# Optimization experiments

Hardware: AMD Instinct MI355X
Metric: run time of the kernel (lower is better)

Reference implementation:

```python
"""Two-layer hybrid decoder trunk with parallel gated token mixers.

Each layer: x += W_o( sum_b sigmoid(gate_b(h)) * P_b(mixer_b(h)) ), h = RMSNorm(x), then x += SwiGLU(RMSNorm(x)).
Mixers (all causal, all fed by ONE combined input projection of h):
  A: RWKV-7 time mixing (data-dependent decay, generalised delta-rule matrix state)
  B: multi-scale causal pooling (windows 2/4/8/16, mean minus self, per-group linear, per-channel scale)
  C: short gated convolution  B * conv3(C * u)
  D: sliding-window (128) grouped-query attention with per-head sinks, QK-norm and rotary
Inputs:  x (BATCH, SEQ, D_MODEL) float32, positions (BATCH, SEQ) int32, stacked per-layer weights.
Output:  (BATCH, SEQ, D_MODEL).
"""
import jax, jax.numpy as jnp
from jax import lax

D_MODEL = 1024
BATCH = 16
SEQ = 4096
DEPTH = 2

RW_HEADS = 8
RW_HEAD_DIM = 64
RW_W = RW_HEADS * RW_HEAD_DIM
DECAY_LORA = 64
ICLR_LORA = 64
GATE_LORA = 128
LNX_EPS = 64e-5
RW_COLS = 3 * RW_W + DECAY_LORA + ICLR_LORA + GATE_LORA
POOL_GROUPS = 4
POOL_W = 512
POOL_GW = POOL_W // POOL_GROUPS
POOL_WINDOWS = (2, 4, 8, 16)
POOL_MAXW = 16
CONV_W = 512
CONV_K = 3
ATT_HQ = 8
ATT_HKV = 2
ATT_G = ATT_HQ // ATT_HKV
ATT_HD = 64
ATT_WINDOW = 128
ATT_BLOCK = 128
ROPE_THETA = 10000.0
ATT_COLS = (ATT_HQ + 2 * ATT_HKV) * ATT_HD
N_BRANCH = 4
GATE_COLS = N_BRANCH * D_MODEL
IN_COLS = RW_COLS + POOL_W + 3 * CONV_W + ATT_COLS + GATE_COLS
IN_SPLITS = (RW_COLS, RW_COLS + POOL_W, RW_COLS + POOL_W + 3 * CONV_W, RW_COLS + POOL_W + 3 * CONV_W + ATT_COLS)
D_FF = ((8 * D_MODEL // 3 + 255) // 256) * 256
NORM_EPS = 1e-6


def rms_norm(x, g):
    xf = x.astype(jnp.float32)
    y = xf * lax.rsqrt(jnp.mean(xf * xf, axis=-1, keepdims=True) + NORM_EPS)
    return (y * g.astype(jnp.float32)).astype(x.dtype)


def token_shift(u):
    return jnp.pad(u, ((0, 0), (1, 0), (0, 0)))[:, :-1]


def wkv7_scan(r, decay, k, v, kk, a):
    b, s, h, n = r.shape

    def step(state, inp):
        r_t, w_t, k_t, v_t, kk_t, a_t = inp
        s_kk = jnp.einsum('bhij,bhj->bhi', state, kk_t)
        state = (state * w_t[:, :, None, :]
                 - s_kk[..., None] * (kk_t * a_t)[:, :, None, :]
                 + v_t[..., None] * k_t[:, :, None, :])
        y_t = jnp.einsum('bhij,bhj->bhi', state, r_t)
        return state, y_t

    xs = tuple(jnp.moveaxis(t, 1, 0) for t in (r, decay, k, v, kk, a))
    state0 = jnp.zeros((b, h, n, n), jnp.float32)
    _, ys = lax.scan(step, state0, xs)
    return jnp.moveaxis(ys, 0, 1)


def rwkv7_mixer(p, mu, w_decay_up, w0, a_up, a0, g_up, k_k, k_a, r_k, lnx_g, lnx_b):
    dt = p.dtype
    b, s, _ = p.shape
    p = p.astype(jnp.float32)
    p = p + (token_shift(p) - p) * mu.astype(jnp.float32)
    r, k, v, wd, ad, gd = jnp.split(
        p, [RW_W, 2 * RW_W, 3 * RW_W, 3 * RW_W + DECAY_LORA, 3 * RW_W + DECAY_LORA + ICLR_LORA], axis=-1)
    w = -jax.nn.softplus(-(w0 + jnp.tanh(wd) @ w_decay_up)) - 0.5
    decay = jnp.exp(-jnp.exp(w))
    a = jax.nn.sigmoid(a0 + ad @ a_up)
    g = jax.nn.sigmoid(gd) @ g_up
    heads = lambda t: t.reshape(b, s, RW_HEADS, RW_HEAD_DIM)
    kk = heads(k * k_k)
    kk = kk / jnp.maximum(jnp.sqrt(jnp.sum(kk * kk, axis=-1, keepdims=True)), 1e-12)
    k = k * (1.0 + (a - 1.0) * k_a)
    rh, kh, vh, ah = heads(r), heads(k), heads(v), heads(a)
    y = wkv7_scan(rh, heads(decay), kh, vh, kk, ah)
    mean = jnp.mean(y, axis=-1, keepdims=True)
    var = jnp.mean(jnp.square(y - mean), axis=-1, keepdims=True)
    y = ((y - mean) * lax.rsqrt(var + LNX_EPS)).reshape(b, s, RW_W) * lnx_g + lnx_b
    bonus = jnp.sum(rh * kh * r_k.astype(jnp.float32), axis=-1, keepdims=True) * vh
    y = y + bonus.reshape(b, s, RW_W)
    return (y * g).astype(dt)


def pool_mixer(u, pool_w, pool_scale):
    dt = u.dtype
    b, s, _ = u.shape
    uf = u.astype(jnp.float32)
    cs = jnp.cumsum(uf, axis=1)
    cs_pad = jnp.pad(cs, ((0, 0), (POOL_MAXW, 0), (0, 0)))
    t = jnp.arange(s)
    outs = []
    for gi, win in enumerate(POOL_WINDOWS):
        sl = slice(gi * POOL_GW, (gi + 1) * POOL_GW)
        lag = cs_pad[:, POOL_MAXW - win:POOL_MAXW - win + s, sl]
        count = jnp.minimum(t + 1, win).astype(jnp.float32)[None, :, None]
        outs.append((cs[..., sl] - lag) / count - uf[..., sl])
    z = jnp.stack(outs, axis=2)
    z = jnp.einsum('bsgc,gcd->bsgd', z, pool_w.astype(jnp.float32)).reshape(b, s, POOL_W)
    return (z * pool_scale.astype(jnp.float32)).astype(dt)


def causal_depthwise_conv(u, w):
    c = u.shape[-1]
    return lax.conv_general_dilated(
        u, w[:, None, :].astype(u.dtype), window_strides=(1,), padding=[(CONV_K - 1, 0)],
        dimension_numbers=('NWC', 'WIO', 'NWC'), feature_group_count=c)


def short_conv_mixer(p, conv_w):
    b_gate, c_gate, u = jnp.split(p, [CONV_W, 2 * CONV_W], axis=-1)
    return b_gate * causal_depthwise_conv(c_gate * u, conv_w)


def rope(x, positions):
    half = x.shape[-1] // 2
    inv = ROPE_THETA ** (-jnp.arange(half, dtype=jnp.float32) * 2.0 / x.shape[-1])
    ang = positions.astype(jnp.float32)[..., None] * inv
    cos, sin = jnp.cos(ang)[:, :, None, :], jnp.sin(ang)[:, :, None, :]
    x1, x2 = x[..., :half], x[..., half:]
    return jnp.concatenate([x1 * cos - x2 * sin, x2 * cos + x1 * sin], axis=-1)


def swa_sink_attention(p, positions, q_norm_g, k_norm_g, sinks):
    dt = p.dtype
    b, s, _ = p.shape
    q, k, v = jnp.split(p, [ATT_HQ * ATT_HD, (ATT_HQ + ATT_HKV) * ATT_HD], axis=-1)
    q = rope(rms_norm(q.reshape(b, s, ATT_HQ, ATT_HD), q_norm_g).astype(jnp.float32), positions)
    k = rope(rms_norm(k.reshape(b, s, ATT_HKV, ATT_HD), k_norm_g).astype(jnp.float32), positions)
    v = v.reshape(b, s, ATT_HKV, ATT_HD).astype(jnp.float32)
    nb = s // ATT_BLOCK
    qb = q.reshape(b, nb, ATT_BLOCK, ATT_HKV, ATT_G, ATT_HD)

    def with_prev(t):
        t = t.reshape(b, nb, ATT_BLOCK, ATT_HKV, ATT_HD)
        prev = jnp.pad(t, ((0, 0), (1, 0), (0, 0), (0, 0), (0, 0)))[:, :-1]
        return jnp.concatenate([prev, t], axis=2)

    kc, vc = with_prev(k), with_prev(v)
    scores = jnp.einsum('bnqkgd,bnjkd->bnkgqj', qb, kc) * (ATT_HD ** -0.5)
    qi = jnp.arange(ATT_BLOCK)[:, None] + ATT_BLOCK
    kj = jnp.arange(2 * ATT_BLOCK)[None, :]
    dist = qi - kj
    band = (dist >= 0) & (dist < ATT_WINDOW)
    has_prev = (jnp.arange(nb)[:, None, None] > 0) | (kj >= ATT_BLOCK)[None]
    mask = band[None] & has_prev
    scores = jnp.where(mask[None, :, None, None], scores, -jnp.inf)
    sink = sinks.astype(jnp.float32).reshape(ATT_HKV, ATT_G)[None, None, :, :, None, None]
    m = jnp.maximum(jnp.max(scores, axis=-1, keepdims=True), sink)
    e = jnp.exp(scores - m)
    probs = e / (jnp.sum(e, axis=-1, keepdims=True) + jnp.exp(sink - m))
    o = jnp.einsum('bnkgqj,bnjkd->bnqkgd', probs, vc).reshape(b, s, ATT_HQ * ATT_HD)
    return o.astype(dt)


def setup_inputs(seed: int = 0) -> dict:
    key = jax.random.key(seed)
    ks = jax.random.split(key, 32)
    f32 = jnp.float32
    nrm = lambda i, shape, scale: jax.random.normal(ks[i], shape, f32) * scale
    L = DEPTH
    x = jax.random.normal(ks[0], (BATCH, SEQ, D_MODEL), f32)
    offset = jax.random.randint(ks[1], (BATCH, 1), 0, 1024, dtype=jnp.int32)
    positions = offset + jnp.arange(SEQ, dtype=jnp.int32)[None, :]
    return {
        'x': x,
        'positions': positions,
        'norm1_g': 1.0 + nrm(2, (L, D_MODEL), 0.02),
        'w_in': nrm(3, (L, D_MODEL, IN_COLS), D_MODEL ** -0.5),
        'shift_mu': jax.random.uniform(ks[4], (L, RW_COLS), f32),
        'w_decay_up': nrm(5, (L, DECAY_LORA, RW_W), 0.1 * DECAY_LORA ** -0.5),
        'w0': jax.random.uniform(ks[6], (L, RW_W), f32, -5.0, -0.5),
        'a_up': nrm(7, (L, ICLR_LORA, RW_W), ICLR_LORA ** -0.5),
        'a0': nrm(8, (L, RW_W), 0.1),
        'g_up': nrm(9, (L, GATE_LORA, RW_W), GATE_LORA ** -0.5),
        'k_k': 0.85 + nrm(10, (L, RW_W), 0.05),
        'k_a': 1.0 + nrm(11, (L, RW_W), 0.05),
        'r_k': nrm(12, (L, RW_HEADS, RW_HEAD_DIM), 0.1),
        'lnx_g': 1.0 + nrm(13, (L, RW_W), 0.02),
        'lnx_b': nrm(14, (L, RW_W), 0.02),
        'w_rwkv_out': nrm(15, (L, RW_W, D_MODEL), RW_W ** -0.5),
        'pool_w': nrm(16, (L, POOL_GROUPS, POOL_GW, POOL_GW), POOL_GW ** -0.5),
        'pool_scale': 1.0 + nrm(17, (L, POOL_W), 0.1),
        'w_pool_out': nrm(18, (L, POOL_W, D_MODEL), POOL_W ** -0.5),
        'conv_w': nrm(19, (L, CONV_K, CONV_W), CONV_K ** -0.5),
        'w_conv_out': nrm(20, (L, CONV_W, D_MODEL), CONV_W ** -0.5),
        'q_norm_g': 1.0 + nrm(21, (L, ATT_HD), 0.02),
        'k_norm_g': 1.0 + nrm(22, (L, ATT_HD), 0.02),
        'sinks': nrm(23, (L, ATT_HQ), 1.0),
        'w_attn_out': nrm(24, (L, ATT_HQ * ATT_HD, D_MODEL), (ATT_HQ * ATT_HD) ** -0.5),
        'w_o': nrm(25, (L, D_MODEL, D_MODEL), D_MODEL ** -0.5),
        'norm2_g': 1.0 + nrm(26, (L, D_MODEL), 0.02),
        'w_ffn_gate': nrm(27, (L, D_MODEL, D_FF), D_MODEL ** -0.5),
        'w_ffn_up': nrm(28, (L, D_MODEL, D_FF), D_MODEL ** -0.5),
        'w_ffn_down': nrm(29, (L, D_FF, D_MODEL), D_FF ** -0.5),
    }


def reference(x, positions, norm1_g, w_in, shift_mu, w_decay_up, w0, a_up, a0, g_up, k_k, k_a, r_k,
              lnx_g, lnx_b, w_rwkv_out, pool_w, pool_scale, w_pool_out, conv_w, w_conv_out,
              q_norm_g, k_norm_g, sinks, w_attn_out, w_o, norm2_g, w_ffn_gate, w_ffn_up, w_ffn_down):
    b, s, d = x.shape
    for i in range(DEPTH):
        h = rms_norm(x, norm1_g[i])
        p = h @ w_in[i]
        p_rw, p_pool, p_conv, p_att, p_gate = jnp.split(p, IN_SPLITS, axis=-1)
        y_a = rwkv7_mixer(p_rw, shift_mu[i], w_decay_up[i], w0[i], a_up[i], a0[i], g_up[i],
                          k_k[i], k_a[i], r_k[i], lnx_g[i], lnx_b[i]) @ w_rwkv_out[i]
        y_b = pool_mixer(p_pool, pool_w[i], pool_scale[i]) @ w_pool_out[i]
        y_c = short_conv_mixer(p_conv, conv_w[i]) @ w_conv_out[i]
        y_d = swa_sink_attention(p_att, positions, q_norm_g[i], k_norm_g[i], sinks[i]) @ w_attn_out[i]
        gates = jax.nn.sigmoid(p_gate.astype(jnp.float32)).reshape(b, s, N_BRANCH, d).astype(x.dtype)
        mixed = (gates[:, :, 0] * y_a + gates[:, :, 1] * y_b
                 + gates[:, :, 2] * y_c + gates[:, :, 3] * y_d)
        x = x + mixed @ w_o[i]
        h = rms_norm(x, norm2_g[i])
        x = x + (jax.nn.silu(h @ w_ffn_gate[i]) * (h @ w_ffn_up[i])) @ w_ffn_down[i]
    return x
```

## Files before the change

### kernel.hip

```cpp
#include <hip/hip_runtime.h>
#include <hip/hip_cooperative_groups.h>
#include <cstdio>
#include <cstdint>
namespace cg = cooperative_groups;

#define LAS __attribute__((address_space(3)))
typedef unsigned short bf16_t;
typedef short bf16x8 __attribute__((ext_vector_type(8)));
typedef float f32x4 __attribute__((ext_vector_type(4)));
typedef float f32x2 __attribute__((ext_vector_type(2)));
typedef unsigned u32x4 __attribute__((ext_vector_type(4)));
typedef unsigned u32x2 __attribute__((ext_vector_type(2)));

constexpr int MTOK = 65536, SEQ = 4096, DM = 1024, NL = 2;
constexpr int RWC = 1792, INC = 8704, DFF = 2816;
constexpr int NTHR = 512;
constexpr size_t MiB = 1u << 20;
constexpr size_t OW_IN = 0, OW_LORA = 8912896, OW_BR = OW_LORA + 393216, OW_O = OW_BR + 2097152, OW_GU = OW_O + 1048576, OW_D = OW_GU + 5767168, LW_ELEMS = OW_D + 2883584;
constexpr size_t WS_W = 0, WS_BONUS = 82 * MiB, WS_ROPE = 84 * MiB, WS_H = 92 * MiB, WS_M3 = 220 * MiB, WS_PRW = 412 * MiB, WS_PPOOL = 636 * MiB,
                 WS_PCONV = 700 * MiB, WS_PATT = 892 * MiB, WS_ALORA = 988 * MiB, WS_END = 1020 * MiB;
constexpr size_t WS_LORA = 636 * MiB, WS_YRAW = 828 * MiB, WS_MA = 892 * MiB, WS_GSCR = 956 * MiB, WS_MIXED = 412 * MiB, WS_ACT = 220 * MiB;
static_assert(2 * LW_ELEMS * 2 <= WS_BONUS, "weights fit");
constexpr int LDS_BYTES = 147456;

struct Params { const void* in[30]; float* out; unsigned char* ws; int ph_lo, ph_hi; };

__device__ __forceinline__ unsigned cvt_pk_bf16(float lo, float hi) { unsigned r; asm volatile("v_cvt_pk_bf16_f32 %0, %1, %2" : "=v"(r) : "v"(lo), "v"(hi)); return r; }
__device__ __forceinline__ void unpack8(const u32x4 w, float (&f)[8]) {
    f[0] = __uint_as_float(w.x << 16); f[1] = __uint_as_float(w.x & 0xffff0000u); f[2] = __uint_as_float(w.y << 16); f[3] = __uint_as_float(w.y & 0xffff0000u);
    f[4] = __uint_as_float(w.z << 16); f[5] = __uint_as_float(w.z & 0xffff0000u); f[6] = __uint_as_float(w.w << 16); f[7] = __uint_as_float(w.w & 0xffff0000u);
}
__device__ __forceinline__ u32x4 pack8(const float (&f)[8]) { u32x4 w; w.x = cvt_pk_bf16(f[0], f[1]); w.y = cvt_pk_bf16(f[2], f[3]); w.z = cvt_pk_bf16(f[4], f[5]); w.w = cvt_pk_bf16(f[6], f[7]); return w; }
__device__ __forceinline__ u32x4 ld16(const bf16_t* p) { return *(const u32x4*)p; }
__device__ __forceinline__ void ld8f(const float* p, float (&f)[8]) { const f32x4 a = *(const f32x4*)p, b = *(const f32x4*)(p + 4); f[0] = a.x; f[1] = a.y; f[2] = a.z; f[3] = a.w; f[4] = b.x; f[5] = b.y; f[6] = b.z; f[7] = b.w; }
__device__ __forceinline__ float sigmoidf_(float x) { return 1.0f / (1.0f + __expf(-x)); }
__device__ __forceinline__ int tid_() { int t = threadIdx.x; asm volatile("" : "+v"(t)); return t; }
__device__ __forceinline__ int bid_() { int b = blockIdx.x; asm volatile("" : "+s"(b)); return b; }
__device__ __forceinline__ float dpp_sum8(float v) {
    v += __builtin_bit_cast(float, __builtin_amdgcn_mov_dpp(__builtin_bit_cast(int, v), 0xB1, 0xF, 0xF, true));
    v += __builtin_bit_cast(float, __builtin_amdgcn_mov_dpp(__builtin_bit_cast(int, v), 0x4E, 0xF, 0xF, true));
    v += __builtin_bit_cast(float, __builtin_amdgcn_mov_dpp(__builtin_bit_cast(int, v), 0x141, 0xF, 0xF, true));
    return v;
}

namespace pg {
constexpr int BM = 256, BK = 64, HALF = 128, HTB = HALF * BK * 2, NXCD = 8, WGM = 8;
__device__ __forceinline__ int lds_byte(int r, int c) { const int st = (r >> 4) * 2 + (c >> 5), rr = r & 15, cc = c & 31, ob = rr * 64 + cc * 2; return st * 1024 + (ob ^ (((ob >> 9) & 1) << 5)); }
__device__ __forceinline__ void stage_rc(int b, int& R, int& C) { const int st = b / 1024, sb = b % 1024, swz = sb ^ (((sb >> 9) & 1) << 5); R = (st >> 1) * 16 + swz / 64; C = (st & 1) * 32 + (swz % 64) / 2; }
__device__ __forceinline__ int perm32(int rho) { const int n = rho >> 4, i = rho & 15; return 8 * (i >> 2) + 4 * n + (i & 3); }

struct GUnit { const char* A; const char* B; unsigned lda2, ldb2; int nt, pm, pn, aux; };

__device__ __forceinline__ bool tile_order(int i, int G, int c, int nM, int nN, int& pm, int& pn) {
    const int nwg = nM * nN; const long L = (long)i * G + c; if (L >= nwg) return false;
    int wgid = (int)L; { const int q = nwg / NXCD, r = nwg % NXCD, xcd = wgid % NXCD, off = wgid / NXCD; wgid = (xcd < r ? xcd * (q + 1) : r * (q + 1) + (xcd - r) * q) + off; }
    const int nig = WGM * nN, gid = wgid / nig, fm = gid * WGM, gsz = (nM - fm) < WGM ? (nM - fm) : WGM;
    pm = fm + ((wgid % nig) % gsz); pn = (wgid % nig) / gsz; return true;
}
struct DenseSched {
    const char* A; const char* B; unsigned lda2, ldb2; int nt, nM, nN, G, c;
    __device__ __forceinline__ bool next(int i, GUnit& u) const {
        int pm, pn; if (!tile_order(i, G, c, nM, nN, pm, pn)) return false;
        u.A = A + (size_t)pm * 256 * lda2; u.B = B + (size_t)pn * 256 * ldb2; u.lda2 = lda2; u.ldb2 = ldb2; u.nt = nt; u.pm = pm; u.pn = pn; u.aux = 0; return true;
    }
};
struct BRSched {
    const char* H; const char* WIN; const char* MA; const char* M3; const char* WBR; int G, c;
    __device__ __forceinline__ bool next(int i, GUnit& u) const {
        int pm, pn; if (!tile_order(i >> 3, G, c, 256, 4, pm, pn)) return false;
        const int sub = i & 7, b = sub >> 1;
        if ((sub & 1) == 0) { u.A = H + (size_t)pm * 256 * 2048; u.lda2 = 2048; u.B = WIN + (size_t)(4608 + b * 1024 + pn * 256) * 2048; u.ldb2 = 2048; u.nt = 16; }
        else { if (b == 0) { u.A = MA + (size_t)pm * 256 * 1024; u.lda2 = 1024; } else { u.A = M3 + (size_t)(b - 1) * 1024 + (size_t)pm * 256 * 3072; u.lda2 = 3072; }
               u.B = WBR + (size_t)b * (1024 * 512 * 2) + (size_t)pn * 256 * 1024; u.ldb2 = 1024; u.nt = 8; }
        u.pm = pm; u.pn = pn; u.aux = sub; return true;
    }
};

template <class Epi, class Sched>
__device__ __forceinline__ void gemm_phase(LAS unsigned char* lds, const Sched& S, const Epi& E) {
    const int tid = tid_(), wid = __builtin_amdgcn_readfirstlane(tid >> 6), lane = tid & 63, wr = wid >> 2, wc = wid & 3, fr = lane & 15, fq = lane >> 4;
    const size_t kstep = (size_t)(BK * 2);
    const unsigned ldsw = (unsigned)wid * 1024u;
    const int aoff = lds_byte(wr * 64 + fr, fq * 8), boff = lds_byte(wc * 32 + fr, fq * 8);
#define PG_SA(b, h) (((b) * 2 + (h)) * HTB)
#define PG_SB(b, h) ((4 + (b) * 2 + (h)) * HTB)
#define PG_STAGE(bufoff, gbase, voff, ld2) do { \
        __builtin_amdgcn_global_load_lds((const unsigned*)((const char*)(gbase) + (voff)), (LAS unsigned*)(lds + (bufoff) + ldsw), 16, 0, 0); \
        __builtin_amdgcn_global_load_lds((const unsigned*)((const char*)(gbase) + (size_t)64 * (ld2) + (voff)), (LAS unsigned*)(lds + (bufoff) + ldsw + 8192), 16, 0, 0); } while (0)
#define PG_LDA(dst, b, h) do { _Pragma("unroll") for (int m = 0; m < 4; ++m) _Pragma("unroll") for (int k = 0; k < 2; ++k) dst[m][k] = *(const LAS bf16x8*)(lds + PG_SA(b, h) + aoff + m * 2048 + k * 1024); } while (0)
#define PG_LDB(dst, b, h) do { _Pragma("unroll") for (int n = 0; n < 2; ++n) _Pragma("unroll") for (int k = 0; k < 2; ++k) dst[n][k] = *(const LAS bf16x8*)(lds + PG_SB(b, h) + boff + n * 2048 + k * 1024); } while (0)
#define PG_MMA(ai, bj, At, Bt) do { __builtin_amdgcn_s_setprio(1); _Pragma("unroll") for (int m = 0; m < 4; ++m) _Pragma("unroll") for (int n = 0; n < 2; ++n) _Pragma("unroll") for (int k = 0; k < 2; ++k) \
        acc[ai][bj][m][n] = __builtin_amdgcn_mfma_f32_16x16x32_bf16(Bt[n][k], At[m][k], acc[ai][bj][m][n], 0, 0, 0); __builtin_amdgcn_s_setprio(0); } while (0)
#define PG_WAIT_V(n) asm volatile("s_waitcnt vmcnt(" #n ")" ::: "memory")
#define PG_WAIT_L(n) asm volatile("s_waitcnt lgkmcnt(" #n ")" ::: "memory")
#define PG_BAR __builtin_amdgcn_s_barrier()
#define PG_SCHED __builtin_amdgcn_sched_barrier(0)
#define PG_BODY(a1, vA1, la1, a2, b2, vA2, vB2, la2, lb2) do { \
            const size_t hA1 = (size_t)128 * (la1), hA2 = (size_t)128 * (la2), hB2 = (size_t)128 * (lb2); \
            const char* a3 = (a2) + kstep; const char* b3 = (b2) + kstep; \
            PG_LDB(B0, 0, 0); PG_LDB(B1, 0, 1); PG_SCHED; PG_LDA(At, 0, 0); PG_STAGE(PG_SA(1, 1), (a1) + hA1, vA1, la1); \
            PG_WAIT_V(8); PG_WAIT_L(0); PG_BAR; PG_MMA(0, 0, At, B0); PG_MMA(0, 1, At, B1); PG_BAR; PG_SCHED; \
            PG_LDA(At, 0, 1); PG_STAGE(PG_SB(0, 0), (b2), vB2, lb2); PG_STAGE(PG_SB(0, 1), (b2) + hB2, vB2, lb2); PG_STAGE(PG_SA(0, 0), (a2), vA2, la2); \
            PG_WAIT_V(8); PG_WAIT_L(0); PG_BAR; PG_MMA(1, 0, At, B0); PG_MMA(1, 1, At, B1); PG_BAR; PG_SCHED; \
            PG_LDB(B0, 1, 0); PG_LDB(B1, 1, 1); PG_SCHED; PG_LDA(At, 1, 0); PG_STAGE(PG_SA(0, 1), (a2) + hA2, vA2, la2); \
            PG_WAIT_V(8); PG_WAIT_L(0); PG_BAR; PG_MMA(0, 0, At, B0); PG_MMA(0, 1, At, B1); PG_BAR; PG_SCHED; \
            PG_LDA(At, 1, 1); PG_STAGE(PG_SB(1, 0), b3, vB2, lb2); PG_STAGE(PG_SB(1, 1), b3 + hB2, vB2, lb2); PG_STAGE(PG_SA(1, 0), a3, vA2, la2); \
            PG_WAIT_V(8); PG_WAIT_L(0); PG_BAR; PG_MMA(1, 0, At, B0); PG_MMA(1, 1, At, B1); PG_BAR; PG_SCHED; } while (0)
    GUnit cur, nxt; int ui = 0;
    if (!S.next(0, cur)) return;
    f32x4 acc[2][2][4][2];
#pragma unroll
    for (int a = 0; a < 2; ++a)
#pragma unroll
        for (int b = 0; b < 2; ++b)
#pragma unroll
            for (int m = 0; m < 4; ++m)
#pragma unroll
                for (int n = 0; n < 2; ++n) acc[a][b][m][n] = (f32x4){0.f, 0.f, 0.f, 0.f};
    bf16x8 At[4][2], B0[2][2], B1[2][2];
    unsigned vAc, vBc;
    { int R0, C0; stage_rc(tid * 16, R0, C0); const int Rb0 = (R0 & ~31) + perm32(R0 & 31); vAc = (unsigned)R0 * cur.lda2 + (unsigned)C0 * 2u; vBc = (unsigned)Rb0 * cur.ldb2 + (unsigned)C0 * 2u; }
    {
        const char* cA = cur.A; const char* cB = cur.B; const size_t hA = (size_t)128 * cur.lda2, hB = (size_t)128 * cur.ldb2;
        PG_STAGE(PG_SB(0, 0), cB, vBc, cur.ldb2); PG_STAGE(PG_SB(0, 1), cB + hB, vBc, cur.ldb2); PG_STAGE(PG_SA(0, 0), cA, vAc, cur.lda2); PG_STAGE(PG_SA(0, 1), cA + hA, vAc, cur.lda2);
        if (wr == 1) PG_BAR;
        PG_WAIT_V(2); PG_BAR;
        PG_STAGE(PG_SB(1, 0), cB + kstep, vBc, cur.ldb2); PG_STAGE(PG_SA(1, 0), cA + kstep, vAc, cur.lda2); PG_STAGE(PG_SB(1, 1), cB + hB + kstep, vBc, cur.ldb2);
        PG_WAIT_V(6); PG_BAR;
    }
    for (;;) {
        const bool has_next = S.next(ui + 1, nxt);
        if (!has_next) nxt = cur;
        const int nt = cur.nt;
        const char* cA = cur.A; const char* cB = cur.B;
        for (int t = 0; t < nt - 2; t += 2)
            PG_BODY(cA + (size_t)(t + 1) * kstep, vAc, cur.lda2, cA + (size_t)(t + 2) * kstep, cB + (size_t)(t + 2) * kstep, vAc, vBc, cur.lda2, cur.ldb2);
        unsigned vAn, vBn;
        { int t2 = tid; asm volatile("" : "+v"(t2)); int R0, C0; stage_rc(t2 * 16, R0, C0); const int Rb0 = (R0 & ~31) + perm32(R0 & 31);
          vAn = (unsigned)R0 * nxt.lda2 + (unsigned)C0 * 2u; vBn = (unsigned)Rb0 * nxt.ldb2 + (unsigned)C0 * 2u; }
        PG_BODY(cA + (size_t)(nt - 1) * kstep, vAc, cur.lda2, nxt.A, nxt.B, vAn, vBn, nxt.lda2, nxt.ldb2);
        if (wr == 0) PG_BAR;
        E(acc, cur, wr, wc, fr, fq);
        if (!has_next) break;
#pragma unroll
        for (int a = 0; a < 2; ++a)
#pragma unroll
            for (int b = 0; b < 2; ++b)
#pragma unroll
                for (int m = 0; m < 4; ++m)
#pragma unroll
                    for (int n = 0; n < 2; ++n) acc[a][b][m][n] = (f32x4){0.f, 0.f, 0.f, 0.f};
        cur = nxt; vAc = vAn; vBc = vBn; ++ui;
        if (wr == 1) PG_BAR;
    }
    PG_WAIT_V(0);
    PG_BAR;
#undef PG_SA
#undef PG_SB
#undef PG_STAGE
#undef PG_LDA
#undef PG_LDB
#undef PG_MMA
#undef PG_WAIT_V
#undef PG_WAIT_L
#undef PG_BAR
#undef PG_SCHED
#undef PG_BODY
}

#define EPI_LOOP(...) \
    _Pragma("unroll") for (int ai = 0; ai < 2; ++ai) _Pragma("unroll") for (int m = 0; m < 4; ++m) _Pragma("unroll") for (int bj = 0; bj < 2; ++bj) { \
        const int row = u.pm * 256 + ai * 128 + wr * 64 + m * 16 + fr; const int tcol = bj * 128 + wc * 32 + 8 * fq; \
        const f32x4 v0 = acc[ai][bj][m][0], v1 = acc[ai][bj][m][1]; float v[8] = {v0[0], v0[1], v0[2], v0[3], v1[0], v1[1], v1[2], v1[3]}; __VA_ARGS__ }

struct EpiIn {
    bf16_t *prw, *ppool, *pconv, *patt;
    __device__ __forceinline__ void operator()(const f32x4 (&acc)[2][2][4][2], const GUnit& u, int wr, int wc, int fr, int fq) const {
        asm volatile("" : "+v"(fr), "+v"(fq));
        bf16_t* base; int ld, ct;
        if (u.pn < 7) { base = prw; ld = 1792; ct = u.pn; } else if (u.pn < 9) { base = ppool; ld = 512; ct = u.pn - 7; }
        else if (u.pn < 15) { base = pconv; ld = 1536; ct = u.pn - 9; } else { base = patt; ld = 768; ct = u.pn - 15; }
        EPI_LOOP({ *(u32x4*)(base + (size_t)row * ld + ct * 256 + tcol) = pack8(v); })
    }
};
struct EpiLora {
    bf16_t* out; const float* w0; const float* a0;
    __device__ __forceinline__ void operator()(const f32x4 (&acc)[2][2][4][2], const GUnit& u, int wr, int wc, int fr, int fq) const {
        asm volatile("" : "+v"(fr), "+v"(fq));
        const float* bias = u.pn < 2 ? w0 + u.pn * 256 : a0 + (u.pn - 2) * 256;
        const bool sg = u.pn < 4;
        EPI_LOOP({ if (sg) { float bv[8]; ld8f(bias + tcol, bv); _Pragma("unroll") for (int j = 0; j < 8; ++j) v[j] = sigmoidf_(v[j] + bv[j]); }
                   *(u32x4*)(out + (size_t)row * 1536 + u.pn * 256 + tcol) = pack8(v); })
    }
};
struct EpiBR {
    u32x4* scr; bf16_t* mixed;
    __device__ __forceinline__ void operator()(const f32x4 (&acc)[2][2][4][2], const GUnit& u, int wr, int wc, int fr, int fq) const {
        asm volatile("" : "+v"(fr), "+v"(fq));
        const bool gate = (u.aux & 1) == 0; const bool first = (u.aux >> 1) == 0;
        EPI_LOOP({ u32x4* sp = scr + ((ai * 4 + m) * 2 + bj) * 512 + ((wr * 4 + wc) * 64 + fq * 16 + fr);
                   if (gate) { _Pragma("unroll") for (int j = 0; j < 8; ++j) v[j] = sigmoidf_(v[j]); *sp = pack8(v); }
                   else { float g[8]; unpack8(*sp, g); bf16_t* mp = mixed + (size_t)row * 1024 + u.pn * 256 + tcol;
                          _Pragma("unroll") for (int j = 0; j < 8; ++j) v[j] *= g[j];
                          if (!first) { float o[8]; unpack8(*(const u32x4*)mp, o); _Pragma("unroll") for (int j = 0; j < 8; ++j) v[j] += o[j]; }
                          *(u32x4*)mp = pack8(v); } })
    }
};
struct EpiRes {
    const float* base; float* out;
    __device__ __forceinline__ void operator()(const f32x4 (&acc)[2][2][4][2], const GUnit& u, int wr, int wc, int fr, int fq) const {
        asm volatile("" : "+v"(fr), "+v"(fq));
        EPI_LOOP({ const size_t off = (size_t)row * 1024 + u.pn * 256 + tcol; const f32x4 b0 = *(const f32x4*)(base + off), b1 = *(const f32x4*)(base + off + 4);
                   *(f32x4*)(out + off) = (f32x4){b0[0] + v[0], b0[1] + v[1], b0[2] + v[2], b0[3] + v[3]}; *(f32x4*)(out + off + 4) = (f32x4){b1[0] + v[4], b1[1] + v[5], b1[2] + v[6], b1[3] + v[7]}; })
    }
};
struct EpiGU {
    bf16_t* act;
    __device__ __forceinline__ void operator()(const f32x4 (&acc)[2][2][4][2], const GUnit& u, int wr, int wc, int fr, int fq) const {
        asm volatile("" : "+v"(fr), "+v"(fq));
#pragma unroll
        for (int ai = 0; ai < 2; ++ai)
#pragma unroll
            for (int m = 0; m < 4; ++m) {
                const int row = u.pm * 256 + ai * 128 + wr * 64 + m * 16 + fr; const int col = u.pn * 128 + wc * 32 + 8 * fq;
                const f32x4 g0 = acc[ai][0][m][0], g1 = acc[ai][0][m][1], u0 = acc[ai][1][m][0], u1 = acc[ai][1][m][1];
                float v[8];
#pragma unroll
                for (int j = 0; j < 4; ++j) { v[j] = g0[j] * sigmoidf_(g0[j]) * u0[j]; v[4 + j] = g1[j] * sigmoidf_(g1[j]) * u1[j]; }
                *(u32x4*)(act + (size_t)row * DFF + col) = pack8(v);
            }
    }
};
}

__device__ __forceinline__ float wave_sum(float v) {
#pragma unroll
    for (int o = 1; o < 64; o <<= 1) v += __shfl_xor(v, o);
    return v;
}
__device__ __forceinline__ void transpose_item(const float* W, int ldw, int k0, int n0, bf16_t* WT, int drow0, int ldd, int dk0, LAS float* scr, int lane) {
#pragma unroll 8
    for (int i = 0; i < 32; ++i) { const int kk = 2 * i + (lane >> 5); scr[kk * 33 + (lane & 31)] = W[(size_t)(k0 + kk) * ldw + n0 + (lane & 31)]; }
    asm volatile("s_waitcnt lgkmcnt(0)" ::: "memory");
    const int c = lane & 7;
#pragma unroll
    for (int j = 0; j < 4; ++j) { const int n = (lane >> 3) + 8 * j; const LAS float* s = scr + (8 * c) * 33 + n;
        u32x4 o; o.x = cvt_pk_bf16(s[0 * 33], s[1 * 33]); o.y = cvt_pk_bf16(s[2 * 33], s[3 * 33]); o.z = cvt_pk_bf16(s[4 * 33], s[5 * 33]); o.w = cvt_pk_bf16(s[6 * 33], s[7 * 33]);
        *(u32x4*)(WT + (size_t)(drow0 + n) * ldd + dk0 + k0 + 8 * c) = o; }
    asm volatile("s_waitcnt lgkmcnt(0)" ::: "memory");
}

__device__ __forceinline__ void prologue_phase(const Params& p, LAS unsigned char* lds) {
    const int tid = tid_(), lane = tid & 63, wave = __builtin_amdgcn_readfirstlane(tid >> 6);
    const int G = gridDim.x; const int gw = bid_() * 8 + wave, NGW = G * 8;
    LAS float* scr = (LAS float*)(lds + wave * 8448);
    bf16_t* Wb = (bf16_t*)(p.ws + WS_W);
    constexpr int PER_LAYER = 4352 + 16 + 16 + 32 + 256 * 3 + 512 + 1408 * 3;
    for (int it = gw; it < NL * PER_LAYER; it += NGW) {
        const int l = it / PER_LAYER; int r = it % PER_LAYER;
        bf16_t* wl = Wb + (size_t)l * LW_ELEMS;
        const float* src; int K, N, ldd, dk0 = 0, mode = 0; bf16_t* dst; int rowoff = 0;
        if (r < 4352) { src = (const float*)p.in[3] + (size_t)l * 1024 * INC; K = 1024; N = INC; dst = wl + OW_IN; ldd = 1024; }
        else if ((r -= 4352) < 16) { src = (const float*)p.in[5] + (size_t)l * 64 * 512; K = 64; N = 512; dst = wl + OW_LORA; ldd = 256; }
        else if ((r -= 16) < 16) { src = (const float*)p.in[7] + (size_t)l * 64 * 512; K = 64; N = 512; dst = wl + OW_LORA; ldd = 256; rowoff = 512; dk0 = 64; }
        else if ((r -= 16) < 32) { src = (const float*)p.in[9] + (size_t)l * 128 * 512; K = 128; N = 512; dst = wl + OW_LORA; ldd = 256; rowoff = 1024; dk0 = 128; }
        else if ((r -= 32) < 256) { src = (const float*)p.in[15] + (size_t)l * 512 * 1024; K = 512; N = 1024; dst = wl + OW_BR; ldd = 512; }
        else if ((r -= 256) < 256) { src = (const float*)p.in[20] + (size_t)l * 512 * 1024; K = 512; N = 1024; dst = wl + OW_BR + 2 * 524288; ldd = 512; }
        else if ((r -= 256) < 256) { src = (const float*)p.in[24] + (size_t)l * 512 * 1024; K = 512; N = 1024; dst = wl + OW_BR + 3 * 524288; ldd = 512; }
        else if ((r -= 256) < 512) { src = (const float*)p.in[25] + (size_t)l * 1024 * 1024; K = 1024; N = 1024; dst = wl + OW_O; ldd = 1024; }
        else if ((r -= 512) < 1408) { src = (const float*)p.in[27] + (size_t)l * 1024 * DFF; K = 1024; N = DFF; dst = wl + OW_GU; ldd = 1024; mode = 1; }
        else if ((r -= 1408) < 1408) { src = (const float*)p.in[28] + (size_t)l * 1024 * DFF; K = 1024; N = DFF; dst = wl + OW_GU; ldd = 1024; mode = 2; }
        else { r -= 1408; src = (const float*)p.in[29] + (size_t)l * DFF * 1024; K = DFF; N = 1024; dst = wl + OW_D; ldd = DFF; }
        const int nblk = N / 32, kb = r / nblk, nb = r % nblk, n0 = nb * 32;
        int drow0 = rowoff + n0;
        if (mode) drow0 = (n0 >> 7) * 256 + (n0 & 127) + (mode == 2 ? 128 : 0);
        transpose_item(src, N, kb * 64, n0, dst, drow0, ldd, dk0, scr, lane);
    }
    const int gt = bid_() * NTHR + tid, NGT = G * NTHR;
    for (int idx = gt; idx < NL * 1536 * 32; idx += NGT) {
        const int l = idx / (1536 * 32), r = idx % (1536 * 32), row = r >> 5, kc = (r & 31) * 8;
        const bool diag = row < 512 ? (kc < 64) : row < 1024 ? (kc >= 64 && kc < 128) : (kc >= 128);
        if (!diag) *(u32x4*)(Wb + (size_t)l * LW_ELEMS + OW_LORA + (size_t)row * 256 + kc) = (u32x4){0u, 0u, 0u, 0u};
    }
    for (int idx = gt; idx < NL * 1024 * 64; idx += NGT) {
        const int l = idx >> 16, r = idx & 65535, n = r & 1023, k0 = (r >> 10) * 8, g = k0 >> 7;
        const float* pw = (const float*)p.in[16] + (size_t)l * 65536 + (size_t)g * 16384 + (size_t)(k0 & 127) * 128;
        const float* sc = (const float*)p.in[17] + l * 512 + g * 128;
        const float* wo = (const float*)p.in[18] + (size_t)l * 512 * 1024 + (size_t)g * 128 * 1024 + n;
        float a[8] = {0.f, 0.f, 0.f, 0.f, 0.f, 0.f, 0.f, 0.f};
        for (int j = 0; j < 128; ++j) { const float w = sc[j] * wo[(size_t)j * 1024];
#pragma unroll
            for (int i = 0; i < 8; ++i) a[i] += pw[i * 128 + j] * w; }
        *(u32x4*)(Wb + (size_t)l * LW_ELEMS + OW_BR + 524288 + (size_t)n * 512 + k0) = pack8(a);
    }
    _Float16* rope = (_Float16*)(p.ws + WS_ROPE);
    const int* pos = (const int*)p.in[1];
    for (int idx = gt; idx < MTOK * 32; idx += NGT) {
        const int m = idx >> 5, i = idx & 31;
        const float inv = powf(10000.0f, -(float)i * 2.0f / 64.0f);
        const float ang = (float)pos[m] * inv;
        rope[(size_t)m * 64 + i] = (_Float16)cosf(ang); rope[(size_t)m * 64 + 32 + i] = (_Float16)sinf(ang);
    }
}

__device__ __forceinline__ void norm_phase(const float* x, const float* g, bf16_t* out) {
    const int tid = tid_(), lane = tid & 63, wave = tid >> 6;
    f32x4 gv[4];
#pragma unroll
    for (int j = 0; j < 4; ++j) gv[j] = *((const f32x4*)g + lane + 64 * j);
    for (int m = bid_() * 8 + wave; m < MTOK; m += gridDim.x * 8) {
        const f32x4* xr = (const f32x4*)(x + (size_t)m * DM) + lane;
        f32x4 v[4]; float s = 0.f;
#pragma unroll
        for (int j = 0; j < 4; ++j) { v[j] = xr[64 * j]; s += (v[j].x * v[j].x + v[j].y * v[j].y) + (v[j].z * v[j].z + v[j].w * v[j].w); }
        const float rstd = 1.0f / sqrtf(wave_sum(s) * (1.0f / DM) + 1e-6f);
        u32x2* o = (u32x2*)(out + (size_t)m * DM) + lane;
#pragma unroll
        for (int j = 0; j < 4; ++j) { u32x2 w; w.x = cvt_pk_bf16(v[j].x * rstd * gv[j].x, v[j].y * rstd * gv[j].y); w.y = cvt_pk_bf16(v[j].z * rstd * gv[j].z, v[j].w * rstd * gv[j].w); o[64 * j] = w; }
    }
}

__device__ __forceinline__ u32x4 qk_prep(const u32x4 raw, const float* g, const _Float16* rp, int c, float scale) {
    float x[8]; unpack8(raw, x);
    float ss = 0.f;
#pragma unroll
    for (int j = 0; j < 8; ++j) ss += x[j] * x[j];
    ss = dpp_sum8(ss);
    const float rstd = 1.0f / sqrtf(ss * (1.0f / 64.0f) + 1e-6f);
    float gg[8]; ld8f(g + c * 8, gg);
    const int ci = (c & 3) * 8;
    float o[8];
#pragma unroll
    for (int j = 0; j < 8; ++j) {
        const float y = x[j] * rstd * gg[j];
        const float pr = __shfl_xor(y, 4);
        const float cs = (float)rp[ci + j], sn = (float)rp[32 + ci + j];
        o[j] = (c < 4 ? y * cs - pr * sn : y * cs + pr * sn) * scale;
    }
    return pack8(o);
}

__device__ __forceinline__ void attn_item(const Params& p, int l, int item, LAS unsigned char* lds) {
    const int tid = tid_(), lane = tid & 63, wave = __builtin_amdgcn_readfirstlane(tid >> 6), fr = lane & 15, fq = lane >> 4;
    const int b = item >> 6, kvh = (item >> 5) & 1, nbk = item & 31;
    const int tok0 = b * SEQ + nbk * 128;
    const bf16_t* PATT = (const bf16_t*)(p.ws + WS_PATT);
    bf16_t* M3 = (bf16_t*)(p.ws + WS_M3);
    const _Float16* rope = (const _Float16*)(p.ws + WS_ROPE);
    const float* qg = (const float*)p.in[21] + l * 64; const float* kg = (const float*)p.in[22] + l * 64;
    LAS bf16_t* Ks = (LAS bf16_t*)lds;
    LAS bf16_t* Vt = (LAS bf16_t*)(lds + 36864);
    LAS bf16_t* Qs = (LAS bf16_t*)(lds + 70656);
    const int c = tid & 7;
#pragma unroll 1
    for (int pass = 0; pass < 4; ++pass) {
        const int row = pass * 64 + (tid >> 3); const int tokk = tok0 - 128 + row; const bool valid = (nbk > 0) || (row >= 128);
        u32x4 kraw = (u32x4){0u, 0u, 0u, 0u}, vraw = kraw;
        const int tk = valid ? tokk : tok0;
        if (valid) { kraw = ld16(PATT + (size_t)tokk * 768 + 512 + kvh * 64 + c * 8); vraw = ld16(PATT + (size_t)tokk * 768 + 640 + kvh * 64 + c * 8); }
        const u32x4 kp = qk_prep(kraw, kg, rope + (size_t)tk * 64, c, 1.0f);
        *(LAS u32x4*)(Ks + row * 72 + c * 8) = kp;
        LAS bf16_t* vp = Vt + (c * 8) * 264 + row;
        vp[0 * 264] = (bf16_t)(vraw.x & 0xffffu); vp[1 * 264] = (bf16_t)(vraw.x >> 16); vp[2 * 264] = (bf16_t)(vraw.y & 0xffffu); vp[3 * 264] = (bf16_t)(vraw.y >> 16);
        vp[4 * 264] = (bf16_t)(vraw.z & 0xffffu); vp[5 * 264] = (bf16_t)(vraw.z >> 16); vp[6 * 264] = (bf16_t)(vraw.w & 0xffffu); vp[7 * 264] = (bf16_t)(vraw.w >> 16);
    }
#pragma unroll 1
    for (int pass = 0; pass < 8; ++pass) {
        const int row = pass * 64 + (tid >> 3); const int g = row >> 7, ql = row & 127; const int tokq = tok0 + ql; const int hq = kvh * 4 + g;
        const u32x4 qraw = ld16(PATT + (size_t)tokq * 768 + hq * 64 + c * 8);
        *(LAS u32x4*)(Qs + row * 72 + c * 8) = qk_prep(qraw, qg, rope + (size_t)tokq * 64, c, 0.125f);
    }
    __syncthreads();
    const int g = wave >> 1; const int hq = kvh * 4 + g;
    const float sink = ((const float*)p.in[23])[l * 8 + hq];
#pragma unroll 1
    for (int pp = 0; pp < 2; ++pp) {
        const int ql0 = (wave & 1) * 64 + pp * 32;
        f32x4 sacc[10][2];
#pragma unroll
        for (int n = 0; n < 10; ++n) { sacc[n][0] = (f32x4){0.f, 0.f, 0.f, 0.f}; sacc[n][1] = sacc[n][0]; }
#pragma unroll
        for (int kk2 = 0; kk2 < 2; ++kk2) {
            const bf16x8 q0 = *(const LAS bf16x8*)(Qs + (g * 128 + ql0 + fr) * 72 + 32 * kk2 + 8 * fq);
            const bf16x8 q1 = *(const LAS bf16x8*)(Qs + (g * 128 + ql0 + 16 + fr) * 72 + 32 * kk2 + 8 * fq);
#pragma unroll
            for (int n = 0; n < 10; ++n) {
                const bf16x8 kf = *(const LAS bf16x8*)(Ks + (ql0 + 16 * n + fr) * 72 + 32 * kk2 + 8 * fq);
                sacc[n][0] = __builtin_amdgcn_mfma_f32_16x16x32_bf16(kf, q0, sacc[n][0], 0, 0, 0);
                sacc[n][1] = __builtin_amdgcn_mfma_f32_16x16x32_bf16(kf, q1, sacc[n][1], 0, 0, 0);
            }
        }
        u32x2 pb[10][2];
#pragma unroll
        for (int mq = 0; mq < 2; ++mq) {
            const int qi = 128 + ql0 + 16 * mq + fr;
            float mx = -__builtin_inff();
#pragma unroll
            for (int n = 0; n < 10; ++n)
#pragma unroll
                for (int j = 0; j < 4; ++j) {
                    const int kj = ql0 + 16 * n + 4 * fq + j; const int dist = qi - kj;
                    const bool ok = (dist >= 0) && (dist < 128) && ((nbk > 0) || (kj >= 128));
                    const float s = ok ? sacc[n][mq][j] : -__builtin_inff();
                    sacc[n][mq][j] = s; mx = fmaxf(mx, s);
                }
            mx = fmaxf(mx, __shfl_xor(mx, 16)); mx = fmaxf(mx, __shfl_xor(mx, 32));
            const float mf = fmaxf(mx, sink);
            float sum = 0.f;
#pragma unroll
            for (int n = 0; n < 10; ++n)
#pragma unroll
                for (int j = 0; j < 4; ++j) { const float e = __expf(sacc[n][mq][j] - mf); sacc[n][mq][j] = e; sum += e; }
            sum += __shfl_xor(sum, 16); sum += __shfl_xor(sum, 32);
            const float inv = 1.0f / (sum + __expf(sink - mf));
#pragma unroll
            for (int n = 0; n < 10; ++n) { pb[n][mq].x = cvt_pk_bf16(sacc[n][mq][0] * inv, sacc[n][mq][1] * inv); pb[n][mq].y = cvt_pk_bf16(sacc[n][mq][2] * inv, sacc[n][mq][3] * inv); }
        }
        f32x4 oacc[4][2];
#pragma unroll
        for (int dt = 0; dt < 4; ++dt) { oacc[dt][0] = (f32x4){0.f, 0.f, 0.f, 0.f}; oacc[dt][1] = oacc[dt][0]; }
#pragma unroll
        for (int kc = 0; kc < 5; ++kc) {
            const u32x4 p0 = (u32x4){pb[2 * kc][0].x, pb[2 * kc][0].y, pb[2 * kc + 1][0].x, pb[2 * kc + 1][0].y};
            const u32x4 p1 = (u32x4){pb[2 * kc][1].x, pb[2 * kc][1].y, pb[2 * kc + 1][1].x, pb[2 * kc + 1][1].y};
#pragma unroll
            for (int dt = 0; dt < 4; ++dt) {
                const LAS bf16_t* vrow = Vt + (16 * dt + fr) * 264 + ql0 + 32 * kc + 4 * fq;
                const u32x2 va = *(const LAS u32x2*)vrow, vb = *(const LAS u32x2*)(vrow + 16);
                const u32x4 vv = (u32x4){va.x, va.y, vb.x, vb.y};
                oacc[dt][0] = __builtin_amdgcn_mfma_f32_16x16x32_bf16(__builtin_bit_cast(bf16x8, vv), __builtin_bit_cast(bf16x8, p0), oacc[dt][0], 0, 0, 0);
                oacc[dt][1] = __builtin_amdgcn_mfma_f32_16x16x32_bf16(__builtin_bit_cast(bf16x8, vv), __builtin_bit_cast(bf16x8, p1), oacc[dt][1], 0, 0, 0);
            }
        }
#pragma unroll
        for (int mq = 0; mq < 2; ++mq)
#pragma unroll
            for (int dt = 0; dt < 4; ++dt) {
                const int ql = ql0 + 16 * mq + fr;
                u32x2 w; w.x = cvt_pk_bf16(oacc[dt][mq][0], oacc[dt][mq][1]); w.y = cvt_pk_bf16(oacc[dt][mq][2], oacc[dt][mq][3]);
                *(u32x2*)(M3 + (size_t)(tok0 + ql) * 1536 + 1024 + hq * 64 + 16 * dt + 4 * fq) = w;
            }
    }
    __syncthreads();
}

__device__ __forceinline__ void mix1_phase(const Params& p, int l, LAS unsigned char* lds) {
    const int tid = tid_(), G = gridDim.x;
    for (int item = bid_(); item < 1024; item += G) attn_item(p, l, item, lds);
    const int gt = bid_() * NTHR + tid, NGT = G * NTHR;
    const bf16_t* PRW = (const bf16_t*)(p.ws + WS_PRW); const bf16_t* PPOOL = (const bf16_t*)(p.ws + WS_PPOOL); const bf16_t* PCONV = (const bf16_t*)(p.ws + WS_PCONV);
    bf16_t* M3 = (bf16_t*)(p.ws + WS_M3); bf16_t* AL = (bf16_t*)(p.ws + WS_ALORA);
    const float* mu = (const float*)p.in[4] + l * RWC;
    for (int idx = gt; idx < MTOK * 32; idx += NGT) {
        const int m = idx >> 5, c8 = (idx & 31) * 8, t = m & (SEQ - 1);
        float cur[8], prv[8], mm[8], o[8];
        unpack8(ld16(PRW + (size_t)m * RWC + 1536 + c8), cur);
        if (t > 0) unpack8(ld16(PRW + (size_t)(m - 1) * RWC + 1536 + c8), prv); else { _Pragma("unroll") for (int j = 0; j < 8; ++j) prv[j] = 0.f; }
        ld8f(mu + 1536 + c8, mm);
#pragma unroll
        for (int j = 0; j < 8; ++j) { const float s = cur[j] + (prv[j] - cur[j]) * mm[j];
            o[j] = c8 < 64 ? (1.0f - 2.0f / (__expf(2.0f * s) + 1.0f)) : (c8 < 128 ? s : sigmoidf_(s)); }
        *(u32x4*)(AL + (size_t)m * 256 + c8) = pack8(o);
    }
    const float* cw = (const float*)p.in[19] + l * 3 * 512;
    for (int idx = gt; idx < MTOK * 64; idx += NGT) {
        const int m = idx >> 6, c8 = (idx & 63) * 8, t = m & (SEQ - 1);
        float bg[8], a[8] = {0.f, 0.f, 0.f, 0.f, 0.f, 0.f, 0.f, 0.f};
        unpack8(ld16(PCONV + (size_t)m * 1536 + c8), bg);
#pragma unroll
        for (int k = 0; k < 3; ++k) {
            if (t - 2 + k >= 0) { float cc[8], uu[8], ww[8];
                unpack8(ld16(PCONV + (size_t)(m - 2 + k) * 1536 + 512 + c8), cc); unpack8(ld16(PCONV + (size_t)(m - 2 + k) * 1536 + 1024 + c8), uu); ld8f(cw + k * 512 + c8, ww);
#pragma unroll
                for (int j = 0; j < 8; ++j) a[j] += ww[j] * (cc[j] * uu[j]); }
        }
#pragma unroll
        for (int j = 0; j < 8; ++j) a[j] *= bg[j];
        *(u32x4*)(M3 + (size_t)m * 1536 + 512 + c8) = pack8(a);
    }
    for (int idx = gt; idx < MTOK * 64; idx += NGT) {
        const int m = idx >> 6, c8 = (idx & 63) * 8, t = m & (SEQ - 1);
        const int win = 2 << (c8 >> 7);
        float u0[8], s[8];
        unpack8(ld16(PPOOL + (size_t)m * 512 + c8), u0);
#pragma unroll
        for (int j = 0; j < 8; ++j) s[j] = u0[j];
        for (int d = 1; d < win; ++d) { if (t - d >= 0) { float uu[8]; unpack8(ld16(PPOOL + (size_t)(m - d) * 512 + c8), uu);
#pragma unroll
                for (int j = 0; j < 8; ++j) s[j] += uu[j]; } }
        const float ic = 1.0f / (float)(t + 1 < win ? t + 1 : win);
#pragma unroll
        for (int j = 0; j < 8; ++j) s[j] = s[j] * ic - u0[j];
        *(u32x4*)(M3 + (size_t)m * 1536 + c8) = pack8(s);
    }
}

constexpr int TC = 32, NCH = SEQ / TC, SROW = 352;
__device__ __forceinline__ void scan_phase(const Params& p, int l, LAS unsigned char* lds) {
    const int tid = tid_(), lane = tid & 63, wave = __builtin_amdgcn_readfirstlane(tid >> 6);
    const bf16_t* PRW = (const bf16_t*)(p.ws + WS_PRW); const bf16_t* LORA = (const bf16_t*)(p.ws + WS_LORA);
    bf16_t* YRAW = (bf16_t*)(p.ws + WS_YRAW); float* BONUS = (float*)(p.ws + WS_BONUS);
    LAS float* inb = (LAS float*)lds;
    LAS float* yb = inb + 2 * TC * SROW;
    for (int item = bid_(); item < 256; item += gridDim.x) {
        const int chain = item >> 1, half = item & 1, b = chain >> 3, head = chain & 7;
        const int pt = tid - 256, t_l = (pt >> 3) & 31, cgi = pt & 7, c0 = cgi * 8, ch = head * 64 + c0;
        float mur[8], muk[8], muv[8], kkc[8], kac[8], rkc[8];
        if (wave >= 4) {
            const float* mu = (const float*)p.in[4] + l * RWC;
            ld8f(mu + ch, mur); ld8f(mu + 512 + ch, muk); ld8f(mu + 1024 + ch, muv);
            ld8f((const float*)p.in[10] + l * 512 + ch, kkc); ld8f((const float*)p.in[11] + l * 512 + ch, kac); ld8f((const float*)p.in[12] + l * 512 + ch, rkc);
        }
        const int row_l = lane >> 3, seg = lane & 7, rr = (wave & 3) * 8 + row_l;
        f32x2 S0 = (f32x2){0.f, 0.f}, S1 = S0, S2 = S0, S3 = S0;
#pragma unroll 1
        for (int n = 0; n <= NCH + 1; ++n) {
            if (wave >= 4) {
                if (n >= 2) {
                    const LAS float* ys = yb + (n & 1) * TC * 32 + t_l * 32 + cgi * 4;
                    const f32x4 yv = *(const LAS f32x4*)ys;
                    u32x2 w; w.x = cvt_pk_bf16(yv[0], yv[1]); w.y = cvt_pk_bf16(yv[2], yv[3]);
                    *(u32x2*)(YRAW + (size_t)(b * SEQ + (n - 2) * TC + t_l) * 512 + head * 64 + half * 32 + cgi * 4) = w;
                }
                if (n < NCH) {
                    const int t = n * TC + t_l; const size_t m = (size_t)b * SEQ + t;
                    float r[8], k[8], v[8], rp[8], kp[8], vp[8], sl[8], al[8];
                    unpack8(ld16(PRW + m * RWC + ch), r); unpack8(ld16(PRW + m * RWC + 512 + ch), k); unpack8(ld16(PRW + m * RWC + 1024 + ch), v);
                    if (t > 0) { unpack8(ld16(PRW + (m - 1) * RWC + ch), rp); unpack8(ld16(PRW + (m - 1) * RWC + 512 + ch), kp); unpack8(ld16(PRW + (m - 1) * RWC + 1024 + ch), vp); }
                    else { _Pragma("unroll") for (int j = 0; j < 8; ++j) { rp[j] = 0.f; kp[j] = 0.f; vp[j] = 0.f; } }
                    unpack8(ld16(LORA + m * 1536 + ch), sl); unpack8(ld16(LORA + m * 1536 + 512 + ch), al);
                    float kkr[8], ss = 0.f, bon = 0.f, dec[8], kpr[8];
#pragma unroll
                    for (int j = 0; j < 8; ++j) {
                        r[j] = r[j] + (rp[j] - r[j]) * mur[j]; k[j] = k[j] + (kp[j] - k[j]) * muk[j]; v[j] = v[j] + (vp[j] - v[j]) * muv[j];
                        dec[j] = __expf(-0.6065306597126334f * sl[j]);
                        kkr[j] = k[j] * kkc[j]; ss += kkr[j] * kkr[j];
                        kpr[j] = k[j] * (1.0f + (al[j] - 1.0f) * kac[j]);
                        bon += r[j] * kpr[j] * rkc[j];
                    }
                    ss = dpp_sum8(ss); bon = dpp_sum8(bon);
                    const float inrm = 1.0f / fmaxf(sqrtf(ss), 1e-12f);
                    LAS float* dst = inb + (n & 1) * TC * SROW + t_l * SROW + c0;
                    f32x4 w0, w1;
                    w0 = (f32x4){kkr[0] * inrm, kkr[1] * inrm, kkr[2] * inrm, kkr[3] * inrm}; w1 = (f32x4){kkr[4] * inrm, kkr[5] * inrm, kkr[6] * inrm, kkr[7] * inrm};
                    *(LAS f32x4*)(dst) = w0; *(LAS f32x4*)(dst + 4) = w1;
                    *(LAS f32x4*)(dst + 192) = (f32x4){w0[0] * al[0], w0[1] * al[1], w0[2] * al[2], w0[3] * al[3]}; *(LAS f32x4*)(dst + 196) = (f32x4){w1[0] * al[4], w1[1] * al[5], w1[2] * al[6], w1[3] * al[7]};
                    *(LAS f32x4*)(dst + 64) = (f32x4){dec[0], dec[1], dec[2], dec[3]}; *(LAS f32x4*)(dst + 68) = (f32x4){dec[4], dec[5], dec[6], dec[7]};
                    *(LAS f32x4*)(dst + 128) = (f32x4){kpr[0], kpr[1], kpr[2], kpr[3]}; *(LAS f32x4*)(dst + 132) = (f32x4){kpr[4], kpr[5], kpr[6], kpr[7]};
                    *(LAS f32x4*)(dst + 256) = (f32x4){r[0], r[1], r[2], r[3]}; *(LAS f32x4*)(dst + 260) = (f32x4){r[4], r[5], r[6], r[7]};
                    if ((cgi >> 2) == half) { LAS float* vd = inb + (n & 1) * TC * SROW + t_l * SROW + 320 + (c0 - 32 * half);
                        *(LAS f32x4*)(vd) = (f32x4){v[0], v[1], v[2], v[3]}; *(LAS f32x4*)(vd + 4) = (f32x4){v[4], v[5], v[6], v[7]}; }
                    if (half == 0 && cgi == 0) BONUS[m * 8 + head] = bon;
                }
            } else if (n >= 1 && n <= NCH) {
                const LAS float* src = inb + ((n - 1) & 1) * TC * SROW + seg * 8;
                LAS float* yd = yb + ((n - 1) & 1) * TC * 32 + rr;
#pragma unroll 2
                for (int tl = 0; tl < TC; ++tl) {
                    const LAS float* s = src + tl * SROW;
                    const f32x4 kkA = *(const LAS f32x4*)(s), kkB = *(const LAS f32x4*)(s + 4);
                    const f32x4 dcA = *(const LAS f32x4*)(s + 64), dcB = *(const LAS f32x4*)(s + 68);
                    const f32x4 kpA = *(const LAS f32x4*)(s + 128), kpB = *(const LAS f32x4*)(s + 132);
                    const f32x4 bvA = *(const LAS f32x4*)(s + 192), bvB = *(const LAS f32x4*)(s + 196);
                    const f32x4 rA = *(const LAS f32x4*)(s + 256), rB = *(const LAS f32x4*)(s + 260);
                    const float vv = s[320 - seg * 8 + rr];
                    f32x2 d2 = S0 * (f32x2){kkA[0], kkA[1]}; d2 += S1 * (f32x2){kkA[2], kkA[3]}; d2 += S2 * (f32x2){kkB[0], kkB[1]}; d2 += S3 * (f32x2){kkB[2], kkB[3]};
                    const float sa = dpp_sum8(d2.x + d2.y);
                    const f32x2 v2 = (f32x2){vv, vv}, nsa = (f32x2){-sa, -sa};
                    S0 = S0 * (f32x2){dcA[0], dcA[1]} + (v2 * (f32x2){kpA[0], kpA[1]} + nsa * (f32x2){bvA[0], bvA[1]});
                    S1 = S1 * (f32x2){dcA[2], dcA[3]} + (v2 * (f32x2){kpA[2], kpA[3]} + nsa * (f32x2){bvA[2], bvA[3]});
                    S2 = S2 * (f32x2){dcB[0], dcB[1]} + (v2 * (f32x2){kpB[0], kpB[1]} + nsa * (f32x2){bvB[0], bvB[1]});
                    S3 = S3 * (f32x2){dcB[2], dcB[3]} + (v2 * (f32x2){kpB[2], kpB[3]} + nsa * (f32x2){bvB[2], bvB[3]});
                    f32x2 y2 = S0 * (f32x2){rA[0], rA[1]}; y2 += S1 * (f32x2){rA[2], rA[3]}; y2 += S2 * (f32x2){rB[0], rB[1]}; y2 += S3 * (f32x2){rB[2], rB[3]};
                    const float y = dpp_sum8(y2.x + y2.y);
                    if (seg == 0) yd[tl * 32] = y;
                }
            }
            __syncthreads();
        }
    }
}

__device__ __forceinline__ void post_phase(const Params& p, int l) {
    const int gt = bid_() * NTHR + tid_(), NGT = gridDim.x * NTHR;
    const bf16_t* PRW = (const bf16_t*)(p.ws + WS_PRW); const bf16_t* LORA = (const bf16_t*)(p.ws + WS_LORA); const bf16_t* YRAW = (const bf16_t*)(p.ws + WS_YRAW);
    const float* BONUS = (const float*)(p.ws + WS_BONUS); bf16_t* MA = (bf16_t*)(p.ws + WS_MA);
    const float* muv = (const float*)p.in[4] + l * RWC + 1024; const float* lg = (const float*)p.in[13] + l * 512; const float* lb = (const float*)p.in[14] + l * 512;
    for (int idx = gt; idx < MTOK * 64; idx += NGT) {
        const int m = idx >> 6, c = (idx & 63) * 8, head = c >> 6, t = m & (SEQ - 1);
        float y[8], cur[8], prv[8], mm[8], g[8], gg[8], bb[8], o[8];
        unpack8(ld16(YRAW + (size_t)m * 512 + c), y);
        float s = 0.f;
#pragma unroll
        for (int j = 0; j < 8; ++j) s += y[j];
        const float mean = dpp_sum8(s) * (1.0f / 64.0f);
        float q = 0.f;
#pragma unroll
        for (int j = 0; j < 8; ++j) { y[j] -= mean; q += y[j] * y[j]; }
        const float rstd = 1.0f / sqrtf(dpp_sum8(q) * (1.0f / 64.0f) + 64e-5f);
        unpack8(ld16(PRW + (size_t)m * RWC + 1024 + c), cur);
        if (t > 0) unpack8(ld16(PRW + (size_t)(m - 1) * RWC + 1024 + c), prv); else { _Pragma("unroll") for (int j = 0; j < 8; ++j) prv[j] = 0.f; }
        ld8f(muv + c, mm); ld8f(lg + c, gg); ld8f(lb + c, bb);
        unpack8(ld16(LORA + (size_t)m * 1536 + 1024 + c), g);
        const float bon = BONUS[(size_t)m * 8 + head];
#pragma unroll
        for (int j = 0; j < 8; ++j) { const float vs = cur[j] + (prv[j] - cur[j]) * mm[j]; o[j] = (y[j] * rstd * gg[j] + bb[j] + bon * vs) * g[j]; }
        *(u32x4*)(MA + (size_t)m * 512 + c) = pack8(o);
    }
}

__global__ void __launch_bounds__(NTHR, 2) hybrid_fwd(Params p) {
    extern __shared__ __attribute__((aligned(16))) unsigned char lds_raw[];
    LAS unsigned char* lds = (LAS unsigned char*)lds_raw;
    cg::grid_group grid = cg::this_grid();
    const int G = gridDim.x;
    unsigned char* ws = p.ws;
    const int lo = p.ph_lo, hi = p.ph_hi;
#define RUN(k) (lo <= (k) && (k) < hi)
#define SYNC(k) do { if (RUN(k) && RUN((k) + 1)) grid.sync(); } while (0)
    if (RUN(0)) {
        prologue_phase(p, lds);
        norm_phase((const float*)p.in[0], (const float*)p.in[2], (bf16_t*)(ws + WS_H));
    }
    SYNC(0);
#pragma unroll 1
    for (int l = 0; l < NL; ++l) {
        const int pb = 1 + 11 * l;
        const char* wl = (const char*)(ws + WS_W) + (size_t)l * LW_ELEMS * 2;
        if (RUN(pb + 0)) {
            pg::DenseSched S{(const char*)(ws + WS_H), wl + OW_IN * 2, 2048u, 2048u, 16, 256, 18, G, bid_()};
            pg::EpiIn E{(bf16_t*)(ws + WS_PRW), (bf16_t*)(ws + WS_PPOOL), (bf16_t*)(ws + WS_PCONV), (bf16_t*)(ws + WS_PATT)};
            pg::gemm_phase(lds, S, E);
        }
        SYNC(pb + 0);
        if (RUN(pb + 1)) mix1_phase(p, l, lds);
        SYNC(pb + 1);
        if (RUN(pb + 2)) {
            pg::DenseSched S{(const char*)(ws + WS_ALORA), wl + OW_LORA * 2, 512u, 512u, 4, 256, 6, G, bid_()};
            pg::EpiLora E{(bf16_t*)(ws + WS_LORA), (const float*)p.in[6] + l * 512, (const float*)p.in[8] + l * 512};
            pg::gemm_phase(lds, S, E);
        }
        SYNC(pb + 2);
        if (RUN(pb + 3)) scan_phase(p, l, lds);
        SYNC(pb + 3);
        if (RUN(pb + 4)) post_phase(p, l);
        SYNC(pb + 4);
        if (RUN(pb + 5)) {
            const int c = bid_();
            pg::BRSched S{(const char*)(ws + WS_H), wl + OW_IN * 2, (const char*)(ws + WS_MA), (const char*)(ws + WS_M3), wl + OW_BR * 2, G, c};
            pg::EpiBR E{(u32x4*)(ws + WS_GSCR + (size_t)c * 131072), (bf16_t*)(ws + WS_MIXED)};
            pg::gemm_phase(lds, S, E);
        }
        SYNC(pb + 5);
        if (RUN(pb + 6)) {
            pg::DenseSched S{(const char*)(ws + WS_MIXED), wl + OW_O * 2, 2048u, 2048u, 16, 256, 4, G, bid_()};
            pg::EpiRes E{l == 0 ? (const float*)p.in[0] : (const float*)p.out, p.out};
            pg::gemm_phase(lds, S, E);
        }
        SYNC(pb + 6);
        if (RUN(pb + 7)) norm_phase(p.out, (const float*)p.in[26] + l * DM, (bf16_t*)(ws + WS_H));
        SYNC(pb + 7);
        if (RUN(pb + 8)) {
            pg::DenseSched S{(const char*)(ws + WS_H), wl + OW_GU * 2, 2048u, 2048u, 16, 256, 22, G, bid_()};
            pg::EpiGU E{(bf16_t*)(ws + WS_ACT)};
            pg::gemm_phase(lds, S, E);
        }
        SYNC(pb + 8);
        if (RUN(pb + 9)) {
            pg::DenseSched S{(const char*)(ws + WS_ACT), wl + OW_D * 2, (unsigned)(DFF * 2), (unsigned)(DFF * 2), 44, 256, 4, G, bid_()};
            pg::EpiRes E{(const float*)p.out, p.out};
            pg::gemm_phase(lds, S, E);
        }
        SYNC(pb + 9);
        if (RUN(pb + 10) && l + 1 < NL) norm_phase(p.out, (const float*)p.in[2] + (l + 1) * DM, (bf16_t*)(ws + WS_H));
        SYNC(pb + 10);
    }
#undef RUN
#undef SYNC
}

constexpr int N_PHASES = 1 + 11 * NL - 1;

extern "C" void kernel_launch(void* const* d_in, const int* in_sizes, int n_in, void* d_out, int out_size, void* d_ws, size_t ws_size, hipStream_t stream) {
    static int grid = 0;
    if (grid == 0) {
        if (n_in != 30 || out_size != MTOK * DM || ws_size < WS_END) { fprintf(stderr, "kernel_launch: unexpected shapes (n_in %d out %d ws %zu)\n", n_in, out_size, ws_size); grid = -1; return; }
        int dev = 0, cus = 0, per_cu = 0;
        (void)hipGetDevice(&dev); (void)hipDeviceGetAttribute(&cus, hipDeviceAttributeMultiprocessorCount, dev);
        (void)hipFuncSetAttribute((const void*)hybrid_fwd, hipFuncAttributeMaxDynamicSharedMemorySize, LDS_BYTES);
        (void)hipOccupancyMaxActiveBlocksPerMultiprocessor(&per_cu, (const void*)hybrid_fwd, NTHR, LDS_BYTES);
        if (per_cu < 1) { fprintf(stderr, "kernel_launch: occupancy query says %d blocks/CU\n", per_cu); per_cu = 1; }
        (void)hipGetLastError();
        grid = cus;
    }
    if (grid < 0) return;
    Params p{};
    for (int i = 0; i < 30; ++i) p.in[i] = d_in[i];
    p.out = (float*)d_out; p.ws = (unsigned char*)d_ws;
#ifdef MULTI_LAUNCH
    for (int ph = 0; ph < N_PHASES; ++ph) { p.ph_lo = ph; p.ph_hi = ph + 1; hipLaunchKernelGGL(hybrid_fwd, dim3(grid), dim3(NTHR), LDS_BYTES, stream, p); }
#else
    p.ph_lo = 0; p.ph_hi = N_PHASES;
    void* args[] = {&p};
    hipError_t e = hipLaunchCooperativeKernel((const void*)hybrid_fwd, dim3(grid), dim3(NTHR), args, LDS_BYTES, stream);
    if (e != hipSuccess) fprintf(stderr, "cooperative launch failed: %s (grid %d)\n", hipGetErrorString(e), grid);
#endif
}
```

Baseline: 9.480 ms.

## Reload kernel args on demand, batch epilogue loads, restructure scan inner loop

Pointers and workspace bases are now read from the kernarg segment on each use instead of being held in registers from the Params struct. Thread ids come from mbcnt plus a wave index computed once and passed down. The residual and branch-gate epilogues issue their global and scratch loads in groups before the arithmetic, and the LoRA bias is loaded once outside the epilogue loop. The RWKV scan inner loop is rewritten with packed f32x2 math and prefetching two steps ahead, and a REPEAT_MASK macro adds optional per-phase repetition for timing. The goal is lower register pressure and better latency hiding, at the cost of extra scalar loads from kernarg memory.

```diff
diff --git a/kernel.hip b/kernel.hip
--- a/kernel.hip
+++ b/kernel.hip
@@ -34,7 +34,14 @@
 __device__ __forceinline__ u32x4 ld16(const bf16_t* p) { return *(const u32x4*)p; }
 __device__ __forceinline__ void ld8f(const float* p, float (&f)[8]) { const f32x4 a = *(const f32x4*)p, b = *(const f32x4*)(p + 4); f[0] = a.x; f[1] = a.y; f[2] = a.z; f[3] = a.w; f[4] = b.x; f[5] = b.y; f[6] = b.z; f[7] = b.w; }
 __device__ __forceinline__ float sigmoidf_(float x) { return 1.0f / (1.0f + __expf(-x)); }
-__device__ __forceinline__ int tid_() { int t = threadIdx.x; asm volatile("" : "+v"(t)); return t; }
+__device__ __forceinline__ const void* karg(int idx) {
+    const __attribute__((address_space(4))) unsigned long long* kp = (const __attribute__((address_space(4))) unsigned long long*)__builtin_amdgcn_kernarg_segment_ptr();
+    asm volatile("" : "+s"(kp));
+    return (const void*)kp[idx];
+}
+#define KWS ((unsigned char*)karg(31))
+#define KOUT ((float*)karg(30))
+__device__ __forceinline__ int tid_(int wv) { int t; asm volatile("v_mbcnt_lo_u32_b32 %0, -1, 0\n\tv_mbcnt_hi_u32_b32 %0, -1, %0" : "=v"(t)); return (wv << 6) | t; }
 __device__ __forceinline__ int bid_() { int b = blockIdx.x; asm volatile("" : "+s"(b)); return b; }
 __device__ __forceinline__ float dpp_sum8(float v) {
     v += __builtin_bit_cast(float, __builtin_amdgcn_mov_dpp(__builtin_bit_cast(int, v), 0xB1, 0xF, 0xF, true));
@@ -77,8 +84,8 @@
 };
 
 template <class Epi, class Sched>
-__device__ __forceinline__ void gemm_phase(LAS unsigned char* lds, const Sched& S, const Epi& E) {
-    const int tid = tid_(), wid = __builtin_amdgcn_readfirstlane(tid >> 6), lane = tid & 63, wr = wid >> 2, wc = wid & 3, fr = lane & 15, fq = lane >> 4;
+__device__ __forceinline__ void gemm_phase(LAS unsigned char* lds, const Sched& S, const Epi& E, const int wv) {
+    const int tid = tid_(wv), wid = __builtin_amdgcn_readfirstlane(tid >> 6), lane = tid & 63, wr = wid >> 2, wc = wid & 3, fr = lane & 15, fq = lane >> 4;
     const size_t kstep = (size_t)(BK * 2);
     const unsigned ldsw = (unsigned)wid * 1024u;
     const int aoff = lds_byte(wr * 64 + fr, fq * 8), boff = lds_byte(wc * 32 + fr, fq * 8);
@@ -189,7 +196,9 @@
         asm volatile("" : "+v"(fr), "+v"(fq));
         const float* bias = u.pn < 2 ? w0 + u.pn * 256 : a0 + (u.pn - 2) * 256;
         const bool sg = u.pn < 4;
-        EPI_LOOP({ if (sg) { float bv[8]; ld8f(bias + tcol, bv); _Pragma("unroll") for (int j = 0; j < 8; ++j) v[j] = sigmoidf_(v[j] + bv[j]); }
+        float bv0[8], bv1[8];
+        if (sg) { ld8f(bias + wc * 32 + 8 * fq, bv0); ld8f(bias + 128 + wc * 32 + 8 * fq, bv1); }
+        EPI_LOOP({ if (sg) { _Pragma("unroll") for (int j = 0; j < 8; ++j) v[j] = sigmoidf_(v[j] + (bj ? bv1[j] : bv0[j])); }
                    *(u32x4*)(out + (size_t)row * 1536 + u.pn * 256 + tcol) = pack8(v); })
     }
 };
@@ -198,20 +207,61 @@
     __device__ __forceinline__ void operator()(const f32x4 (&acc)[2][2][4][2], const GUnit& u, int wr, int wc, int fr, int fq) const {
         asm volatile("" : "+v"(fr), "+v"(fq));
         const bool gate = (u.aux & 1) == 0; const bool first = (u.aux >> 1) == 0;
-        EPI_LOOP({ u32x4* sp = scr + ((ai * 4 + m) * 2 + bj) * 512 + ((wr * 4 + wc) * 64 + fq * 16 + fr);
-                   if (gate) { _Pragma("unroll") for (int j = 0; j < 8; ++j) v[j] = sigmoidf_(v[j]); *sp = pack8(v); }
-                   else { float g[8]; unpack8(*sp, g); bf16_t* mp = mixed + (size_t)row * 1024 + u.pn * 256 + tcol;
-                          _Pragma("unroll") for (int j = 0; j < 8; ++j) v[j] *= g[j];
-                          if (!first) { float o[8]; unpack8(*(const u32x4*)mp, o); _Pragma("unroll") for (int j = 0; j < 8; ++j) v[j] += o[j]; }
-                          *(u32x4*)mp = pack8(v); } })
+        const int tix = (wr * 4 + wc) * 64 + fq * 16 + fr;
+        if (gate) {
+            EPI_LOOP({ _Pragma("unroll") for (int j = 0; j < 8; ++j) v[j] = sigmoidf_(v[j]); scr[((ai * 4 + m) * 2 + bj) * 512 + tix] = pack8(v); })
+        } else {
+#pragma unroll
+            for (int aq = 0; aq < 4; ++aq) {
+                const int ai = aq >> 1, m0 = (aq & 1) * 2;
+                u32x4 gq[4][2], oq[4][2];
+#pragma unroll
+                for (int m = m0; m < m0 + 2; ++m)
+#pragma unroll
+                    for (int bj = 0; bj < 2; ++bj) {
+                        gq[m][bj] = scr[((ai * 4 + m) * 2 + bj) * 512 + tix];
+                        const int row = u.pm * 256 + ai * 128 + wr * 64 + m * 16 + fr; const int tcol = bj * 128 + wc * 32 + 8 * fq;
+                        if (!first) oq[m][bj] = *(const u32x4*)(mixed + (size_t)row * 1024 + u.pn * 256 + tcol);
+                    }
+#pragma unroll
+                for (int m = m0; m < m0 + 2; ++m)
+#pragma unroll
+                    for (int bj = 0; bj < 2; ++bj) {
+                        const int row = u.pm * 256 + ai * 128 + wr * 64 + m * 16 + fr; const int tcol = bj * 128 + wc * 32 + 8 * fq;
+                        const f32x4 v0 = acc[ai][bj][m][0], v1 = acc[ai][bj][m][1]; float v[8] = {v0[0], v0[1], v0[2], v0[3], v1[0], v1[1], v1[2], v1[3]};
+                        float g[8]; unpack8(gq[m][bj], g);
+#pragma unroll
+                        for (int j = 0; j < 8; ++j) v[j] *= g[j];
+                        if (!first) { float o[8]; unpack8(oq[m][bj], o); _Pragma("unroll") for (int j = 0; j < 8; ++j) v[j] += o[j]; }
+                        *(u32x4*)(mixed + (size_t)row * 1024 + u.pn * 256 + tcol) = pack8(v);
+                    }
+            }
+        }
     }
 };
 struct EpiRes {
     const float* base; float* out;
     __device__ __forceinline__ void operator()(const f32x4 (&acc)[2][2][4][2], const GUnit& u, int wr, int wc, int fr, int fq) const {
         asm volatile("" : "+v"(fr), "+v"(fq));
-        EPI_LOOP({ const size_t off = (size_t)row * 1024 + u.pn * 256 + tcol; const f32x4 b0 = *(const f32x4*)(base + off), b1 = *(const f32x4*)(base + off + 4);
-                   *(f32x4*)(out + off) = (f32x4){b0[0] + v[0], b0[1] + v[1], b0[2] + v[2], b0[3] + v[3]}; *(f32x4*)(out + off + 4) = (f32x4){b1[0] + v[4], b1[1] + v[5], b1[2] + v[6], b1[3] + v[7]}; })
+#pragma unroll
+        for (int aq = 0; aq < 4; ++aq) {
+            const int ai = aq >> 1, m0 = (aq & 1) * 2;
+            f32x4 b0[4][2], b1[4][2];
+#pragma unroll
+            for (int m = m0; m < m0 + 2; ++m)
+#pragma unroll
+                for (int bj = 0; bj < 2; ++bj) {
+                    const size_t off = (size_t)(u.pm * 256 + ai * 128 + wr * 64 + m * 16 + fr) * 1024 + u.pn * 256 + bj * 128 + wc * 32 + 8 * fq;
+                    b0[m][bj] = *(const f32x4*)(base + off); b1[m][bj] = *(const f32x4*)(base + off + 4);
+                }
+#pragma unroll
+            for (int m = m0; m < m0 + 2; ++m)
+#pragma unroll
+                for (int bj = 0; bj < 2; ++bj) {
+                    const size_t off = (size_t)(u.pm * 256 + ai * 128 + wr * 64 + m * 16 + fr) * 1024 + u.pn * 256 + bj * 128 + wc * 32 + 8 * fq;
+                    *(f32x4*)(out + off) = b0[m][bj] + acc[ai][bj][m][0]; *(f32x4*)(out + off + 4) = b1[m][bj] + acc[ai][bj][m][1];
+                }
+        }
     }
 };
 struct EpiGU {
@@ -250,27 +300,27 @@
     asm volatile("s_waitcnt lgkmcnt(0)" ::: "memory");
 }
 
-__device__ __forceinline__ void prologue_phase(const Params& p, LAS unsigned char* lds) {
-    const int tid = tid_(), lane = tid & 63, wave = __builtin_amdgcn_readfirstlane(tid >> 6);
+__device__ __forceinline__ void prologue_phase(const Params& p, LAS unsigned char* lds, const int wv) {
+    const int tid = tid_(wv), lane = tid & 63, wave = __builtin_amdgcn_readfirstlane(tid >> 6);
     const int G = gridDim.x; const int gw = bid_() * 8 + wave, NGW = G * 8;
     LAS float* scr = (LAS float*)(lds + wave * 8448);
-    bf16_t* Wb = (bf16_t*)(p.ws + WS_W);
+    bf16_t* Wb = (bf16_t*)(KWS + WS_W);
     constexpr int PER_LAYER = 4352 + 16 + 16 + 32 + 256 * 3 + 512 + 1408 * 3;
     for (int it = gw; it < NL * PER_LAYER; it += NGW) {
         const int l = it / PER_LAYER; int r = it % PER_LAYER;
         bf16_t* wl = Wb + (size_t)l * LW_ELEMS;
         const float* src; int K, N, ldd, dk0 = 0, mode = 0; bf16_t* dst; int rowoff = 0;
-        if (r < 4352) { src = (const float*)p.in[3] + (size_t)l * 1024 * INC; K = 1024; N = INC; dst = wl + OW_IN; ldd = 1024; }
-        else if ((r -= 4352) < 16) { src = (const float*)p.in[5] + (size_t)l * 64 * 512; K = 64; N = 512; dst = wl + OW_LORA; ldd = 256; }
-        else if ((r -= 16) < 16) { src = (const float*)p.in[7] + (size_t)l * 64 * 512; K = 64; N = 512; dst = wl + OW_LORA; ldd = 256; rowoff = 512; dk0 = 64; }
-        else if ((r -= 16) < 32) { src = (const float*)p.in[9] + (size_t)l * 128 * 512; K = 128; N = 512; dst = wl + OW_LORA; ldd = 256; rowoff = 1024; dk0 = 128; }
-        else if ((r -= 32) < 256) { src = (const float*)p.in[15] + (size_t)l * 512 * 1024; K = 512; N = 1024; dst = wl + OW_BR; ldd = 512; }
-        else if ((r -= 256) < 256) { src = (const float*)p.in[20] + (size_t)l * 512 * 1024; K = 512; N = 1024; dst = wl + OW_BR + 2 * 524288; ldd = 512; }
-        else if ((r -= 256) < 256) { src = (const float*)p.in[24] + (size_t)l * 512 * 1024; K = 512; N = 1024; dst = wl + OW_BR + 3 * 524288; ldd = 512; }
-        else if ((r -= 256) < 512) { src = (const float*)p.in[25] + (size_t)l * 1024 * 1024; K = 1024; N = 1024; dst = wl + OW_O; ldd = 1024; }
-        else if ((r -= 512) < 1408) { src = (const float*)p.in[27] + (size_t)l * 1024 * DFF; K = 1024; N = DFF; dst = wl + OW_GU; ldd = 1024; mode = 1; }
-        else if ((r -= 1408) < 1408) { src = (const float*)p.in[28] + (size_t)l * 1024 * DFF; K = 1024; N = DFF; dst = wl + OW_GU; ldd = 1024; mode = 2; }
-        else { r -= 1408; src = (const float*)p.in[29] + (size_t)l * DFF * 1024; K = DFF; N = 1024; dst = wl + OW_D; ldd = DFF; }
+        if (r < 4352) { src = (const float*)karg(3) + (size_t)l * 1024 * INC; K = 1024; N = INC; dst = wl + OW_IN; ldd = 1024; }
+        else if ((r -= 4352) < 16) { src = (const float*)karg(5) + (size_t)l * 64 * 512; K = 64; N = 512; dst = wl + OW_LORA; ldd = 256; }
+        else if ((r -= 16) < 16) { src = (const float*)karg(7) + (size_t)l * 64 * 512; K = 64; N = 512; dst = wl + OW_LORA; ldd = 256; rowoff = 512; dk0 = 64; }
+        else if ((r -= 16) < 32) { src = (const float*)karg(9) + (size_t)l * 128 * 512; K = 128; N = 512; dst = wl + OW_LORA; ldd = 256; rowoff = 1024; dk0 = 128; }
+        else if ((r -= 32) < 256) { src = (const float*)karg(15) + (size_t)l * 512 * 1024; K = 512; N = 1024; dst = wl + OW_BR; ldd = 512; }
+        else if ((r -= 256) < 256) { src = (const float*)karg(20) + (size_t)l * 512 * 1024; K = 512; N = 1024; dst = wl + OW_BR + 2 * 524288; ldd = 512; }
+        else if ((r -= 256) < 256) { src = (const float*)karg(24) + (size_t)l * 512 * 1024; K = 512; N = 1024; dst = wl + OW_BR + 3 * 524288; ldd = 512; }
+        else if ((r -= 256) < 512) { src = (const float*)karg(25) + (size_t)l * 1024 * 1024; K = 1024; N = 1024; dst = wl + OW_O; ldd = 1024; }
+        else if ((r -= 512) < 1408) { src = (const float*)karg(27) + (size_t)l * 1024 * DFF; K = 1024; N = DFF; dst = wl + OW_GU; ldd = 1024; mode = 1; }
+        else if ((r -= 1408) < 1408) { src = (const float*)karg(28) + (size_t)l * 1024 * DFF; K = 1024; N = DFF; dst = wl + OW_GU; ldd = 1024; mode = 2; }
+        else { r -= 1408; src = (const float*)karg(29) + (size_t)l * DFF * 1024; K = DFF; N = 1024; dst = wl + OW_D; ldd = DFF; }
         const int nblk = N / 32, kb = r / nblk, nb = r % nblk, n0 = nb * 32;
         int drow0 = rowoff + n0;
         if (mode) drow0 = (n0 >> 7) * 256 + (n0 & 127) + (mode == 2 ? 128 : 0);
@@ -284,17 +334,17 @@
     }
     for (int idx = gt; idx < NL * 1024 * 64; idx += NGT) {
         const int l = idx >> 16, r = idx & 65535, n = r & 1023, k0 = (r >> 10) * 8, g = k0 >> 7;
-        const float* pw = (const float*)p.in[16] + (size_t)l * 65536 + (size_t)g * 16384 + (size_t)(k0 & 127) * 128;
-        const float* sc = (const float*)p.in[17] + l * 512 + g * 128;
-        const float* wo = (const float*)p.in[18] + (size_t)l * 512 * 1024 + (size_t)g * 128 * 1024 + n;
+        const float* pw = (const float*)karg(16) + (size_t)l * 65536 + (size_t)g * 16384 + (size_t)(k0 & 127) * 128;
+        const float* sc = (const float*)karg(17) + l * 512 + g * 128;
+        const float* wo = (const float*)karg(18) + (size_t)l * 512 * 1024 + (size_t)g * 128 * 1024 + n;
         float a[8] = {0.f, 0.f, 0.f, 0.f, 0.f, 0.f, 0.f, 0.f};
         for (int j = 0; j < 128; ++j) { const float w = sc[j] * wo[(size_t)j * 1024];
 #pragma unroll
             for (int i = 0; i < 8; ++i) a[i] += pw[i * 128 + j] * w; }
         *(u32x4*)(Wb + (size_t)l * LW_ELEMS + OW_BR + 524288 + (size_t)n * 512 + k0) = pack8(a);
     }
-    _Float16* rope = (_Float16*)(p.ws + WS_ROPE);
-    const int* pos = (const int*)p.in[1];
+    _Float16* rope = (_Float16*)(KWS + WS_ROPE);
+    const int* pos = (const int*)karg(1);
     for (int idx = gt; idx < MTOK * 32; idx += NGT) {
         const int m = idx >> 5, i = idx & 31;
         const float inv = powf(10000.0f, -(float)i * 2.0f / 64.0f);
@@ -303,8 +353,8 @@
     }
 }
 
-__device__ __forceinline__ void norm_phase(const float* x, const float* g, bf16_t* out) {
-    const int tid = tid_(), lane = tid & 63, wave = tid >> 6;
+__device__ __forceinline__ void norm_phase(const float* x, const float* g, bf16_t* out, const int wv) {
+    const int tid = tid_(wv), lane = tid & 63, wave = tid >> 6;
     f32x4 gv[4];
 #pragma unroll
     for (int j = 0; j < 4; ++j) gv[j] = *((const f32x4*)g + lane + 64 * j);
@@ -340,14 +390,14 @@
     return pack8(o);
 }
 
-__device__ __forceinline__ void attn_item(const Params& p, int l, int item, LAS unsigned char* lds) {
-    const int tid = tid_(), lane = tid & 63, wave = __builtin_amdgcn_readfirstlane(tid >> 6), fr = lane & 15, fq = lane >> 4;
+__device__ __forceinline__ void attn_item(const Params& p, int l, int item, LAS unsigned char* lds, const int wv) {
+    const int tid = tid_(wv), lane = tid & 63, wave = __builtin_amdgcn_readfirstlane(tid >> 6), fr = lane & 15, fq = lane >> 4;
     const int b = item >> 6, kvh = (item >> 5) & 1, nbk = item & 31;
     const int tok0 = b * SEQ + nbk * 128;
-    const bf16_t* PATT = (const bf16_t*)(p.ws + WS_PATT);
-    bf16_t* M3 = (bf16_t*)(p.ws + WS_M3);
-    const _Float16* rope = (const _Float16*)(p.ws + WS_ROPE);
-    const float* qg = (const float*)p.in[21] + l * 64; const float* kg = (const float*)p.in[22] + l * 64;
+    const bf16_t* PATT = (const bf16_t*)(KWS + WS_PATT);
+    bf16_t* M3 = (bf16_t*)(KWS + WS_M3);
+    const _Float16* rope = (const _Float16*)(KWS + WS_ROPE);
+    const float* qg = (const float*)karg(21) + l * 64; const float* kg = (const float*)karg(22) + l * 64;
     LAS bf16_t* Ks = (LAS bf16_t*)lds;
     LAS bf16_t* Vt = (LAS bf16_t*)(lds + 36864);
     LAS bf16_t* Qs = (LAS bf16_t*)(lds + 70656);
@@ -372,7 +422,7 @@
     }
     __syncthreads();
     const int g = wave >> 1; const int hq = kvh * 4 + g;
-    const float sink = ((const float*)p.in[23])[l * 8 + hq];
+    const float sink = ((const float*)karg(23))[l * 8 + hq];
 #pragma unroll 1
     for (int pp = 0; pp < 2; ++pp) {
         const int ql0 = (wave & 1) * 64 + pp * 32;
@@ -444,13 +494,13 @@
     __syncthreads();
 }
 
-__device__ __forceinline__ void mix1_phase(const Params& p, int l, LAS unsigned char* lds) {
-    const int tid = tid_(), G = gridDim.x;
-    for (int item = bid_(); item < 1024; item += G) attn_item(p, l, item, lds);
+__device__ __forceinline__ void mix1_phase(const Params& p, int l, LAS unsigned char* lds, const int wv) {
+    const int tid = tid_(wv), G = gridDim.x;
+    for (int item = bid_(); item < 1024; item += G) attn_item(p, l, item, lds, wv);
     const int gt = bid_() * NTHR + tid, NGT = G * NTHR;
-    const bf16_t* PRW = (const bf16_t*)(p.ws + WS_PRW); const bf16_t* PPOOL = (const bf16_t*)(p.ws + WS_PPOOL); const bf16_t* PCONV = (const bf16_t*)(p.ws + WS_PCONV);
-    bf16_t* M3 = (bf16_t*)(p.ws + WS_M3); bf16_t* AL = (bf16_t*)(p.ws + WS_ALORA);
-    const float* mu = (const float*)p.in[4] + l * RWC;
+    const bf16_t* PRW = (const bf16_t*)(KWS + WS_PRW); const bf16_t* PPOOL = (const bf16_t*)(KWS + WS_PPOOL); const bf16_t* PCONV = (const bf16_t*)(KWS + WS_PCONV);
+    bf16_t* M3 = (bf16_t*)(KWS + WS_M3); bf16_t* AL = (bf16_t*)(KWS + WS_ALORA);
+    const float* mu = (const float*)karg(4) + l * RWC;
     for (int idx = gt; idx < MTOK * 32; idx += NGT) {
         const int m = idx >> 5, c8 = (idx & 31) * 8, t = m & (SEQ - 1);
         float cur[8], prv[8], mm[8], o[8];
@@ -462,7 +512,7 @@
             o[j] = c8 < 64 ? (1.0f - 2.0f / (__expf(2.0f * s) + 1.0f)) : (c8 < 128 ? s : sigmoidf_(s)); }
         *(u32x4*)(AL + (size_t)m * 256 + c8) = pack8(o);
     }
-    const float* cw = (const float*)p.in[19] + l * 3 * 512;
+    const float* cw = (const float*)karg(19) + l * 3 * 512;
     for (int idx = gt; idx < MTOK * 64; idx += NGT) {
         const int m = idx >> 6, c8 = (idx & 63) * 8, t = m & (SEQ - 1);
         float bg[8], a[8] = {0.f, 0.f, 0.f, 0.f, 0.f, 0.f, 0.f, 0.f};
@@ -496,25 +546,38 @@
 }
 
 constexpr int TC = 32, NCH = SEQ / TC, SROW = 352;
-__device__ __forceinline__ void scan_phase(const Params& p, int l, LAS unsigned char* lds) {
-    const int tid = tid_(), lane = tid & 63, wave = __builtin_amdgcn_readfirstlane(tid >> 6);
-    const bf16_t* PRW = (const bf16_t*)(p.ws + WS_PRW); const bf16_t* LORA = (const bf16_t*)(p.ws + WS_LORA);
-    bf16_t* YRAW = (bf16_t*)(p.ws + WS_YRAW); float* BONUS = (float*)(p.ws + WS_BONUS);
+__device__ __forceinline__ float dpp_sum16(float v) {
+    v += __builtin_bit_cast(float, __builtin_amdgcn_mov_dpp(__builtin_bit_cast(int, v), 0xB1, 0xF, 0xF, true));
+    v += __builtin_bit_cast(float, __builtin_amdgcn_mov_dpp(__builtin_bit_cast(int, v), 0x4E, 0xF, 0xF, true));
+    v += __builtin_bit_cast(float, __builtin_amdgcn_mov_dpp(__builtin_bit_cast(int, v), 0x141, 0xF, 0xF, true));
+    v += __builtin_bit_cast(float, __builtin_amdgcn_mov_dpp(__builtin_bit_cast(int, v), 0x140, 0xF, 0xF, true));
+    return v;
+}
+__device__ __forceinline__ void scan_phase(const Params& p, int l, LAS unsigned char* lds, const int wv) {
+    const int tid = tid_(wv), lane = tid & 63, wave = __builtin_amdgcn_readfirstlane(tid >> 6);
+    const bf16_t* PRW = (const bf16_t*)(KWS + WS_PRW); const bf16_t* LORA = (const bf16_t*)(KWS + WS_LORA);
+    bf16_t* YRAW = (bf16_t*)(KWS + WS_YRAW); float* BONUS = (float*)(KWS + WS_BONUS);
     LAS float* inb = (LAS float*)lds;
     LAS float* yb = inb + 2 * TC * SROW;
     for (int item = bid_(); item < 256; item += gridDim.x) {
         const int chain = item >> 1, half = item & 1, b = chain >> 3, head = chain & 7;
         const int pt = tid - 256, t_l = (pt >> 3) & 31, cgi = pt & 7, c0 = cgi * 8, ch = head * 64 + c0;
-        float mur[8], muk[8], muv[8], kkc[8], kac[8], rkc[8];
+        const float* mu = (const float*)karg(4) + l * RWC + ch; const float* ckk = (const float*)karg(10) + l * 512 + ch; const float* cka = (const float*)karg(11) + l * 512 + ch; const float* crk = (const float*)karg(12) + l * 512 + ch;
+        u32x4 raw[8], rawb[8];
+        const bf16_t* prw0 = PRW + ((size_t)b * SEQ + t_l) * RWC + ch; const bf16_t* lor0 = LORA + ((size_t)b * SEQ + t_l) * 1536 + ch;
+#define SCAN_LOAD(dst, n_) do { const bf16_t* q_ = prw0 + (size_t)(n_) * TC * RWC; const bf16_t* lq_ = lor0 + (size_t)(n_) * TC * 1536; \
+            dst[0] = ld16(q_); dst[1] = ld16(q_ + 512); dst[2] = ld16(q_ + 1024); \
+            if ((n_) * TC + t_l > 0) { dst[3] = ld16(q_ - RWC); dst[4] = ld16(q_ - RWC + 512); dst[5] = ld16(q_ - RWC + 1024); } \
+            else { dst[3] = (u32x4){0u, 0u, 0u, 0u}; dst[4] = dst[3]; dst[5] = dst[3]; } \
+            dst[6] = ld16(lq_); dst[7] = ld16(lq_ + 512); } while (0)
         if (wave >= 4) {
-            const float* mu = (const float*)p.in[4] + l * RWC;
-            ld8f(mu + ch, mur); ld8f(mu + 512 + ch, muk); ld8f(mu + 1024 + ch, muv);
-            ld8f((const float*)p.in[10] + l * 512 + ch, kkc); ld8f((const float*)p.in[11] + l * 512 + ch, kac); ld8f((const float*)p.in[12] + l * 512 + ch, rkc);
-        }
-        const int row_l = lane >> 3, seg = lane & 7, rr = (wave & 3) * 8 + row_l;
-        f32x2 S0 = (f32x2){0.f, 0.f}, S1 = S0, S2 = S0, S3 = S0;
+            SCAN_LOAD(raw, 0);
+        }
+        const int seg = lane & 15, rg = lane >> 4, rr0 = (wave & 3) * 8 + rg * 2;
+        f32x2 Sa0 = (f32x2){0.f, 0.f}, Sa1 = Sa0, Sb0 = Sa0, Sb1 = Sa0;
 #pragma unroll 1
-        for (int n = 0; n <= NCH + 1; ++n) {
+        for (int n2 = 0; n2 <= NCH + 1; n2 += 2) {
+        { const int n = n2;
             if (wave >= 4) {
                 if (n >= 2) {
                     const LAS float* ys = yb + (n & 1) * TC * 32 + t_l * 32 + cgi * 4;
@@ -523,12 +586,12 @@
                     *(u32x2*)(YRAW + (size_t)(b * SEQ + (n - 2) * TC + t_l) * 512 + head * 64 + half * 32 + cgi * 4) = w;
                 }
                 if (n < NCH) {
-                    const int t = n * TC + t_l; const size_t m = (size_t)b * SEQ + t;
+                    if (n + 1 < NCH) SCAN_LOAD(rawb, n + 1);
+                    const size_t m = (size_t)b * SEQ + n * TC + t_l;
+                    float mur[8], muk[8], muv[8], kkc[8], kac[8], rkc[8];
+                    ld8f(mu, mur); ld8f(mu + 512, muk); ld8f(mu + 1024, muv); ld8f(ckk, kkc); ld8f(cka, kac); ld8f(crk, rkc);
                     float r[8], k[8], v[8], rp[8], kp[8], vp[8], sl[8], al[8];
-                    unpack8(ld16(PRW + m * RWC + ch), r); unpack8(ld16(PRW + m * RWC + 512 + ch), k); unpack8(ld16(PRW + m * RWC + 1024 + ch), v);
-                    if (t > 0) { unpack8(ld16(PRW + (m - 1) * RWC + ch), rp); unpack8(ld16(PRW + (m - 1) * RWC + 512 + ch), kp); unpack8(ld16(PRW + (m - 1) * RWC + 1024 + ch), vp); }
-                    else { _Pragma("unroll") for (int j = 0; j < 8; ++j) { rp[j] = 0.f; kp[j] = 0.f; vp[j] = 0.f; } }
-                    unpack8(ld16(LORA + m * 1536 + ch), sl); unpack8(ld16(LORA + m * 1536 + 512 + ch), al);
+                    unpack8(raw[0], r); unpack8(raw[1], k); unpack8(raw[2], v); unpack8(raw[3], rp); unpack8(raw[4], kp); unpack8(raw[5], vp); unpack8(raw[6], sl); unpack8(raw[7], al);
                     float kkr[8], ss = 0.f, bon = 0.f, dec[8], kpr[8];
 #pragma unroll
                     for (int j = 0; j < 8; ++j) {
@@ -553,39 +616,125 @@
                     if (half == 0 && cgi == 0) BONUS[m * 8 + head] = bon;
                 }
             } else if (n >= 1 && n <= NCH) {
-                const LAS float* src = inb + ((n - 1) & 1) * TC * SROW + seg * 8;
-                LAS float* yd = yb + ((n - 1) & 1) * TC * 32 + rr;
-#pragma unroll 2
-                for (int tl = 0; tl < TC; ++tl) {
-                    const LAS float* s = src + tl * SROW;
-                    const f32x4 kkA = *(const LAS f32x4*)(s), kkB = *(const LAS f32x4*)(s + 4);
-                    const f32x4 dcA = *(const LAS f32x4*)(s + 64), dcB = *(const LAS f32x4*)(s + 68);
-                    const f32x4 kpA = *(const LAS f32x4*)(s + 128), kpB = *(const LAS f32x4*)(s + 132);
-                    const f32x4 bvA = *(const LAS f32x4*)(s + 192), bvB = *(const LAS f32x4*)(s + 196);
-                    const f32x4 rA = *(const LAS f32x4*)(s + 256), rB = *(const LAS f32x4*)(s + 260);
-                    const float vv = s[320 - seg * 8 + rr];
-                    f32x2 d2 = S0 * (f32x2){kkA[0], kkA[1]}; d2 += S1 * (f32x2){kkA[2], kkA[3]}; d2 += S2 * (f32x2){kkB[0], kkB[1]}; d2 += S3 * (f32x2){kkB[2], kkB[3]};
-                    const float sa = dpp_sum8(d2.x + d2.y);
-                    const f32x2 v2 = (f32x2){vv, vv}, nsa = (f32x2){-sa, -sa};
-                    S0 = S0 * (f32x2){dcA[0], dcA[1]} + (v2 * (f32x2){kpA[0], kpA[1]} + nsa * (f32x2){bvA[0], bvA[1]});
-                    S1 = S1 * (f32x2){dcA[2], dcA[3]} + (v2 * (f32x2){kpA[2], kpA[3]} + nsa * (f32x2){bvA[2], bvA[3]});
-                    S2 = S2 * (f32x2){dcB[0], dcB[1]} + (v2 * (f32x2){kpB[0], kpB[1]} + nsa * (f32x2){bvB[0], bvB[1]});
-                    S3 = S3 * (f32x2){dcB[2], dcB[3]} + (v2 * (f32x2){kpB[2], kpB[3]} + nsa * (f32x2){bvB[2], bvB[3]});
-                    f32x2 y2 = S0 * (f32x2){rA[0], rA[1]}; y2 += S1 * (f32x2){rA[2], rA[3]}; y2 += S2 * (f32x2){rB[0], rB[1]}; y2 += S3 * (f32x2){rB[2], rB[3]};
-                    const float y = dpp_sum8(y2.x + y2.y);
-                    if (seg == 0) yd[tl * 32] = y;
+                const LAS float* src = inb + ((n - 1) & 1) * TC * SROW + seg * 4;
+                const LAS float* vsrc = inb + ((n - 1) & 1) * TC * SROW + 320 + rr0;
+                LAS float* yd = yb + ((n - 1) & 1) * TC * 32 + rr0;
+#define SCAN_RD2(q_, tl_) do { const LAS float* s_ = src + (tl_) * SROW; kkq[q_] = *(const LAS f32x4*)(s_); dcq[q_] = *(const LAS f32x4*)(s_ + 64); kpq[q_] = *(const LAS f32x4*)(s_ + 128); \
+                    bvq[q_] = *(const LAS f32x4*)(s_ + 192); rvq[q_] = *(const LAS f32x4*)(s_ + 256); vvq[q_] = *(const LAS f32x2*)(vsrc + (tl_) * SROW); } while (0)
+                f32x4 kkq[4], dcq[4], kpq[4], bvq[4], rvq[4]; f32x2 vvq[4];
+                SCAN_RD2(0, 0); SCAN_RD2(1, 1);
+#pragma unroll 1
+                for (int tl4 = 0; tl4 < TC; tl4 += 4) {
+                    float yA[4], yB[4];
+#pragma unroll
+                    for (int u = 0; u < 4; ++u) {
+                        { const int tn = tl4 + u + 2 < TC ? tl4 + u + 2 : TC - 1; SCAN_RD2((u + 2) & 3, tn); }
+                        const f32x4 kk = kkq[u], dc = dcq[u], kp = kpq[u], bv = bvq[u], rv = rvq[u]; const f32x2 vv = vvq[u];
+                        const f32x2 kk0 = (f32x2){kk[0], kk[1]}, kk1 = (f32x2){kk[2], kk[3]};
+                        const f32x2 kp0 = (f32x2){kp[0], kp[1]}, kp1 = (f32x2){kp[2], kp[3]}, bv0 = (f32x2){bv[0], bv[1]}, bv1 = (f32x2){bv[2], bv[3]};
+                        const f32x2 dc0 = (f32x2){dc[0], dc[1]}, dc1 = (f32x2){dc[2], dc[3]};
+                        const f32x2 r0 = (f32x2){rv[0], rv[1]}, r1 = (f32x2){rv[2], rv[3]};
+                        const f32x2 va = (f32x2){vv.x, vv.x}, vb = (f32x2){vv.y, vv.y};
+                        f32x2 da = Sa0 * kk0; da += Sa1 * kk1; f32x2 db = Sb0 * kk0; db += Sb1 * kk1;
+                        const float saa = dpp_sum16(da.x + da.y), sab = dpp_sum16(db.x + db.y);
+                        const f32x2 na = (f32x2){-saa, -saa}, nb = (f32x2){-sab, -sab};
+                        Sa0 = Sa0 * dc0 + (va * kp0 + na * bv0); Sa1 = Sa1 * dc1 + (va * kp1 + na * bv1);
+                        Sb0 = Sb0 * dc0 + (vb * kp0 + nb * bv0); Sb1 = Sb1 * dc1 + (vb * kp1 + nb * bv1);
+                        f32x2 ya = Sa0 * r0; ya += Sa1 * r1; f32x2 yb2 = Sb0 * r0; yb2 += Sb1 * r1;
+                        yA[u] = dpp_sum16(ya.x + ya.y); yB[u] = dpp_sum16(yb2.x + yb2.y);
+                    }
+                    const float y0 = seg == 0 ? yA[0] : seg == 1 ? yA[1] : seg == 2 ? yA[2] : yA[3];
+                    const float y1 = seg == 0 ? yB[0] : seg == 1 ? yB[1] : seg == 2 ? yB[2] : yB[3];
+                    if (seg < 4) *(LAS f32x2*)(yd + (tl4 + seg) * 32) = (f32x2){y0, y1};
                 }
+#undef SCAN_RD2
             }
             __syncthreads();
         }
-    }
-}
-
-__device__ __forceinline__ void post_phase(const Params& p, int l) {
-    const int gt = bid_() * NTHR + tid_(), NGT = gridDim.x * NTHR;
-    const bf16_t* PRW = (const bf16_t*)(p.ws + WS_PRW); const bf16_t* LORA = (const bf16_t*)(p.ws + WS_LORA); const bf16_t* YRAW = (const bf16_t*)(p.ws + WS_YRAW);
-    const float* BONUS = (const float*)(p.ws + WS_BONUS); bf16_t* MA = (bf16_t*)(p.ws + WS_MA);
-    const float* muv = (const float*)p.in[4] + l * RWC + 1024; const float* lg = (const float*)p.in[13] + l * 512; const float* lb = (const float*)p.in[14] + l * 512;
+        { const int n = n2 + 1;
+            if (wave >= 4) {
+                if (n >= 2) {
+                    const LAS float* ys = yb + (n & 1) * TC * 32 + t_l * 32 + cgi * 4;
+                    const f32x4 yv = *(const LAS f32x4*)ys;
+                    u32x2 w; w.x = cvt_pk_bf16(yv[0], yv[1]); w.y = cvt_pk_bf16(yv[2], yv[3]);
+                    *(u32x2*)(YRAW + (size_t)(b * SEQ + (n - 2) * TC + t_l) * 512 + head * 64 + half * 32 + cgi * 4) = w;
+                }
+                if (n < NCH) {
+                    if (n + 1 < NCH) SCAN_LOAD(raw, n + 1);
+                    const size_t m = (size_t)b * SEQ + n * TC + t_l;
+                    float mur[8], muk[8], muv[8], kkc[8], kac[8], rkc[8];
+                    ld8f(mu, mur); ld8f(mu + 512, muk); ld8f(mu + 1024, muv); ld8f(ckk, kkc); ld8f(cka, kac); ld8f(crk, rkc);
+                    float r[8], k[8], v[8], rp[8], kp[8], vp[8], sl[8], al[8];
+                    unpack8(rawb[0], r); unpack8(rawb[1], k); unpack8(rawb[2], v); unpack8(rawb[3], rp); unpack8(rawb[4], kp); unpack8(rawb[5], vp); unpack8(rawb[6], sl); unpack8(rawb[7], al);
+                    float kkr[8], ss = 0.f, bon = 0.f, dec[8], kpr[8];
+#pragma unroll
+                    for (int j = 0; j < 8; ++j) {
+                        r[j] = r[j] + (rp[j] - r[j]) * mur[j]; k[j] = k[j] + (kp[j] - k[j]) * muk[j]; v[j] = v[j] + (vp[j] - v[j]) * muv[j];
+                        dec[j] = __expf(-0.6065306597126334f * sl[j]);
+                        kkr[j] = k[j] * kkc[j]; ss += kkr[j] * kkr[j];
+                        kpr[j] = k[j] * (1.0f + (al[j] - 1.0f) * kac[j]);
+                        bon += r[j] * kpr[j] * rkc[j];
+                    }
+                    ss = dpp_sum8(ss); bon = dpp_sum8(bon);
+                    const float inrm = 1.0f / fmaxf(sqrtf(ss), 1e-12f);
+                    LAS float* dst = inb + (n & 1) * TC * SROW + t_l * SROW + c0;
+                    f32x4 w0, w1;
+                    w0 = (f32x4){kkr[0] * inrm, kkr[1] * inrm, kkr[2] * inrm, kkr[3] * inrm}; w1 = (f32x4){kkr[4] * inrm, kkr[5] * inrm, kkr[6] * inrm, kkr[7] * inrm};
+                    *(LAS f32x4*)(dst) = w0; *(LAS f32x4*)(dst + 4) = w1;
+                    *(LAS f32x4*)(dst + 192) = (f32x4){w0[0] * al[0], w0[1] * al[1], w0[2] * al[2], w0[3] * al[3]}; *(LAS f32x4*)(dst + 196) = (f32x4){w1[0] * al[4], w1[1] * al[5], w1[2] * al[6], w1[3] * al[7]};
+                    *(LAS f32x4*)(dst + 64) = (f32x4){dec[0], dec[1], dec[2], dec[3]}; *(LAS f32x4*)(dst + 68) = (f32x4){dec[4], dec[5], dec[6], dec[7]};
+                    *(LAS f32x4*)(dst + 128) = (f32x4){kpr[0], kpr[1], kpr[2], kpr[3]}; *(LAS f32x4*)(dst + 132) = (f32x4){kpr[4], kpr[5], kpr[6], kpr[7]};
+                    *(LAS f32x4*)(dst + 256) = (f32x4){r[0], r[1], r[2], r[3]}; *(LAS f32x4*)(dst + 260) = (f32x4){r[4], r[5], r[6], r[7]};
+                    if ((cgi >> 2) == half) { LAS float* vd = inb + (n & 1) * TC * SROW + t_l * SROW + 320 + (c0 - 32 * half);
+                        *(LAS f32x4*)(vd) = (f32x4){v[0], v[1], v[2], v[3]}; *(LAS f32x4*)(vd + 4) = (f32x4){v[4], v[5], v[6], v[7]}; }
+                    if (half == 0 && cgi == 0) BONUS[m * 8 + head] = bon;
+                }
+            } else if (n >= 1 && n <= NCH) {
+                const LAS float* src = inb + ((n - 1) & 1) * TC * SROW + seg * 4;
+                const LAS float* vsrc = inb + ((n - 1) & 1) * TC * SROW + 320 + rr0;
+                LAS float* yd = yb + ((n - 1) & 1) * TC * 32 + rr0;
+#define SCAN_RD2(q_, tl_) do { const LAS float* s_ = src + (tl_) * SROW; kkq[q_] = *(const LAS f32x4*)(s_); dcq[q_] = *(const LAS f32x4*)(s_ + 64); kpq[q_] = *(const LAS f32x4*)(s_ + 128); \
+                    bvq[q_] = *(const LAS f32x4*)(s_ + 192); rvq[q_] = *(const LAS f32x4*)(s_ + 256); vvq[q_] = *(const LAS f32x2*)(vsrc + (tl_) * SROW); } while (0)
+                f32x4 kkq[4], dcq[4], kpq[4], bvq[4], rvq[4]; f32x2 vvq[4];
+                SCAN_RD2(0, 0); SCAN_RD2(1, 1);
+#pragma unroll 1
+                for (int tl4 = 0; tl4 < TC; tl4 += 4) {
+                    float yA[4], yB[4];
+#pragma unroll
+                    for (int u = 0; u < 4; ++u) {
+                        { const int tn = tl4 + u + 2 < TC ? tl4 + u + 2 : TC - 1; SCAN_RD2((u + 2) & 3, tn); }
+                        const f32x4 kk = kkq[u], dc = dcq[u], kp = kpq[u], bv = bvq[u], rv = rvq[u]; const f32x2 vv = vvq[u];
+                        const f32x2 kk0 = (f32x2){kk[0], kk[1]}, kk1 = (f32x2){kk[2], kk[3]};
+                        const f32x2 kp0 = (f32x2){kp[0], kp[1]}, kp1 = (f32x2){kp[2], kp[3]}, bv0 = (f32x2){bv[0], bv[1]}, bv1 = (f32x2){bv[2], bv[3]};
+                        const f32x2 dc0 = (f32x2){dc[0], dc[1]}, dc1 = (f32x2){dc[2], dc[3]};
+                        const f32x2 r0 = (f32x2){rv[0], rv[1]}, r1 = (f32x2){rv[2], rv[3]};
+                        const f32x2 va = (f32x2){vv.x, vv.x}, vb = (f32x2){vv.y, vv.y};
+                        f32x2 da = Sa0 * kk0; da += Sa1 * kk1; f32x2 db = Sb0 * kk0; db += Sb1 * kk1;
+                        const float saa = dpp_sum16(da.x + da.y), sab = dpp_sum16(db.x + db.y);
+                        const f32x2 na = (f32x2){-saa, -saa}, nb = (f32x2){-sab, -sab};
+                        Sa0 = Sa0 * dc0 + (va * kp0 + na * bv0); Sa1 = Sa1 * dc1 + (va * kp1 + na * bv1);
+                        Sb0 = Sb0 * dc0 + (vb * kp0 + nb * bv0); Sb1 = Sb1 * dc1 + (vb * kp1 + nb * bv1);
+                        f32x2 ya = Sa0 * r0; ya += Sa1 * r1; f32x2 yb2 = Sb0 * r0; yb2 += Sb1 * r1;
+                        yA[u] = dpp_sum16(ya.x + ya.y); yB[u] = dpp_sum16(yb2.x + yb2.y);
+                    }
+                    const float y0 = seg == 0 ? yA[0] : seg == 1 ? yA[1] : seg == 2 ? yA[2] : yA[3];
+                    const float y1 = seg == 0 ? yB[0] : seg == 1 ? yB[1] : seg == 2 ? yB[2] : yB[3];
+                    if (seg < 4) *(LAS f32x2*)(yd + (tl4 + seg) * 32) = (f32x2){y0, y1};
+                }
+#undef SCAN_RD2
+            }
+            __syncthreads();
+        }
+        }
+#undef SCAN_LOAD
+    }
+}
+
+__device__ __forceinline__ void post_phase(const Params& p, int l, const int wv) {
+    const int gt = bid_() * NTHR + tid_(wv), NGT = gridDim.x * NTHR;
+    const bf16_t* PRW = (const bf16_t*)(KWS + WS_PRW); const bf16_t* LORA = (const bf16_t*)(KWS + WS_LORA); const bf16_t* YRAW = (const bf16_t*)(KWS + WS_YRAW);
+    const float* BONUS = (const float*)(KWS + WS_BONUS); bf16_t* MA = (bf16_t*)(KWS + WS_MA);
+    const float* muv = (const float*)karg(4) + l * RWC + 1024; const float* lg = (const float*)karg(13) + l * 512; const float* lb = (const float*)karg(14) + l * 512;
     for (int idx = gt; idx < MTOK * 64; idx += NGT) {
         const int m = idx >> 6, c = (idx & 63) * 8, head = c >> 6, t = m & (SEQ - 1);
         float y[8], cur[8], prv[8], mm[8], g[8], gg[8], bb[8], o[8];
@@ -613,66 +762,70 @@
     extern __shared__ __attribute__((aligned(16))) unsigned char lds_raw[];
     LAS unsigned char* lds = (LAS unsigned char*)lds_raw;
     cg::grid_group grid = cg::this_grid();
+    const int wv = __builtin_amdgcn_readfirstlane((int)threadIdx.x >> 6);
     const int G = gridDim.x;
-    unsigned char* ws = p.ws;
     const int lo = p.ph_lo, hi = p.ph_hi;
 #define RUN(k) (lo <= (k) && (k) < hi)
+#ifndef REPEAT_MASK
+#define REPEAT_MASK 0
+#endif
+#define REP(k) _Pragma("unroll 1") for (int rep_ = 0; rep_ < 1 + ((REPEAT_MASK >> (k)) & 1); ++rep_)
 #define SYNC(k) do { if (RUN(k) && RUN((k) + 1)) grid.sync(); } while (0)
     if (RUN(0)) {
-        prologue_phase(p, lds);
-        norm_phase((const float*)p.in[0], (const float*)p.in[2], (bf16_t*)(ws + WS_H));
+        prologue_phase(p, lds, wv);
+        norm_phase((const float*)karg(0), (const float*)karg(2), (bf16_t*)(KWS + WS_H), wv);
     }
     SYNC(0);
 #pragma unroll 1
     for (int l = 0; l < NL; ++l) {
         const int pb = 1 + 11 * l;
-        const char* wl = (const char*)(ws + WS_W) + (size_t)l * LW_ELEMS * 2;
-        if (RUN(pb + 0)) {
-            pg::DenseSched S{(const char*)(ws + WS_H), wl + OW_IN * 2, 2048u, 2048u, 16, 256, 18, G, bid_()};
-            pg::EpiIn E{(bf16_t*)(ws + WS_PRW), (bf16_t*)(ws + WS_PPOOL), (bf16_t*)(ws + WS_PCONV), (bf16_t*)(ws + WS_PATT)};
-            pg::gemm_phase(lds, S, E);
+        const char* wl = (const char*)(KWS + WS_W) + (size_t)l * LW_ELEMS * 2;
+        if (RUN(pb + 0)) REP(0) {
+            pg::DenseSched S{(const char*)(KWS + WS_H), wl + OW_IN * 2, 2048u, 2048u, 16, 256, 18, G, bid_()};
+            pg::EpiIn E{(bf16_t*)(KWS + WS_PRW), (bf16_t*)(KWS + WS_PPOOL), (bf16_t*)(KWS + WS_PCONV), (bf16_t*)(KWS + WS_PATT)};
+            pg::gemm_phase(lds, S, E, wv);
         }
         SYNC(pb + 0);
-        if (RUN(pb + 1)) mix1_phase(p, l, lds);
+        if (RUN(pb + 1)) REP(1) mix1_phase(p, l, lds, wv);
         SYNC(pb + 1);
-        if (RUN(pb + 2)) {
-            pg::DenseSched S{(const char*)(ws + WS_ALORA), wl + OW_LORA * 2, 512u, 512u, 4, 256, 6, G, bid_()};
-            pg::EpiLora E{(bf16_t*)(ws + WS_LORA), (const float*)p.in[6] + l * 512, (const float*)p.in[8] + l * 512};
-            pg::gemm_phase(lds, S, E);
+        if (RUN(pb + 2)) REP(2) {
+            pg::DenseSched S{(const char*)(KWS + WS_ALORA), wl + OW_LORA * 2, 512u, 512u, 4, 256, 6, G, bid_()};
+            pg::EpiLora E{(bf16_t*)(KWS + WS_LORA), (const float*)karg(6) + l * 512, (const float*)karg(8) + l * 512};
+            pg::gemm_phase(lds, S, E, wv);
         }
         SYNC(pb + 2);
-        if (RUN(pb + 3)) scan_phase(p, l, lds);
+        if (RUN(pb + 3)) REP(3) scan_phase(p, l, lds, wv);
         SYNC(pb + 3);
-        if (RUN(pb + 4)) post_phase(p, l);
+        if (RUN(pb + 4)) REP(4) post_phase(p, l, wv);
         SYNC(pb + 4);
-        if (RUN(pb + 5)) {
+        if (RUN(pb + 5)) REP(5) {
             const int c = bid_();
-            pg::BRSched S{(const char*)(ws + WS_H), wl + OW_IN * 2, (const char*)(ws + WS_MA), (const char*)(ws + WS_M3), wl + OW_BR * 2, G, c};
-            pg::EpiBR E{(u32x4*)(ws + WS_GSCR + (size_t)c * 131072), (bf16_t*)(ws + WS_MIXED)};
-            pg::gemm_phase(lds, S, E);
+            pg::BRSched S{(const char*)(KWS + WS_H), wl + OW_IN * 2, (const char*)(KWS + WS_MA), (const char*)(KWS + WS_M3), wl + OW_BR * 2, G, c};
+            pg::EpiBR E{(u32x4*)(KWS + WS_GSCR + (size_t)c * 131072), (bf16_t*)(KWS + WS_MIXED)};
+            pg::gemm_phase(lds, S, E, wv);
         }
         SYNC(pb + 5);
         if (RUN(pb + 6)) {
-            pg::DenseSched S{(const char*)(ws + WS_MIXED), wl + OW_O * 2, 2048u, 2048u, 16, 256, 4, G, bid_()};
-            pg::EpiRes E{l == 0 ? (const float*)p.in[0] : (const float*)p.out, p.out};
-            pg::gemm_phase(lds, S, E);
+            pg::DenseSched S{(const char*)(KWS + WS_MIXED), wl + OW_O * 2, 2048u, 2048u, 16, 256, 4, G, bid_()};
+            pg::EpiRes E{l == 0 ? (const float*)karg(0) : (const float*)KOUT, KOUT};
+            pg::gemm_phase(lds, S, E, wv);
         }
         SYNC(pb + 6);
-        if (RUN(pb + 7)) norm_phase(p.out, (const float*)p.in[26] + l * DM, (bf16_t*)(ws + WS_H));
+        if (RUN(pb + 7)) REP(7) norm_phase(KOUT, (const float*)karg(26) + l * DM, (bf16_t*)(KWS + WS_H), wv);
         SYNC(pb + 7);
-        if (RUN(pb + 8)) {
-            pg::DenseSched S{(const char*)(ws + WS_H), wl + OW_GU * 2, 2048u, 2048u, 16, 256, 22, G, bid_()};
-            pg::EpiGU E{(bf16_t*)(ws + WS_ACT)};
-            pg::gemm_phase(lds, S, E);
+        if (RUN(pb + 8)) REP(8) {
+            pg::DenseSched S{(const char*)(KWS + WS_H), wl + OW_GU * 2, 2048u, 2048u, 16, 256, 22, G, bid_()};
+            pg::EpiGU E{(bf16_t*)(KWS + WS_ACT)};
+            pg::gemm_phase(lds, S, E, wv);
         }
         SYNC(pb + 8);
         if (RUN(pb + 9)) {
-            pg::DenseSched S{(const char*)(ws + WS_ACT), wl + OW_D * 2, (unsigned)(DFF * 2), (unsigned)(DFF * 2), 44, 256, 4, G, bid_()};
-            pg::EpiRes E{(const float*)p.out, p.out};
-            pg::gemm_phase(lds, S, E);
+            pg::DenseSched S{(const char*)(KWS + WS_ACT), wl + OW_D * 2, (unsigned)(DFF * 2), (unsigned)(DFF * 2), 44, 256, 4, G, bid_()};
+            pg::EpiRes E{(const float*)KOUT, KOUT};
+            pg::gemm_phase(lds, S, E, wv);
         }
         SYNC(pb + 9);
-        if (RUN(pb + 10) && l + 1 < NL) norm_phase(p.out, (const float*)p.in[2] + (l + 1) * DM, (bf16_t*)(ws + WS_H));
+        if (RUN(pb + 10) && l + 1 < NL) norm_phase(KOUT, (const float*)karg(2) + (l + 1) * DM, (bf16_t*)(KWS + WS_H), wv);
         SYNC(pb + 10);
     }
 #undef RUN
```

Result: faster. 9.071 ms (-4.3%).
